# Optimization experiments

Measured on AMD Instinct MI355X. Metric: run time of the kernel, lower is better.

The kernel has to match this reference:

```python
"""One inference step of a hybrid diffusion / flow-matching backbone (DEPTH layers).

Each layer uses the same weights for context and latent tokens and has two sub-layers.

Sub-layer 1 is an adaLN-modulated sandwich-RMSNorm around three parallel token mixers,
all fed by one combined input projection:
  A) order-2 Hyena long convolution: a bidirectional implicit filter applied via FFT,
  B) multi-head latent attention: low-rank KV plus a decoupled rotary key with 2-D axial positions,
  C) short gated convolution: y = B * conv3(C * u).
Each branch is projected to D_MODEL; the branches are merged by per-channel sigmoid gates,
then one output projection is applied.

Sub-layer 2 is an adaLN-modulated sandwich-RMSNorm around a gated ConvFFN
with a depthwise width-3 convolution.

Context tokens are modulated by c_ctx and read only context tokens.
Latent tokens are modulated by c and read latent and context tokens.

Inputs:
  x_prompt  (BATCH, SEQ, D_MODEL)                   context tokens of new requests (group i)
  x_sample  (DEC_BATCH, DEC_SEQ, D_MODEL)           noisy latent tokens on a GRID_W-wide grid (group ii)
  c         (DEC_BATCH, D_MODEL)                    conditioning vectors of group ii
  cache_ckv (DEC_BATCH, DEPTH, PAST_LEN, KV_LORA)   cached RMS-normalised context KV latents
  cache_kpe (DEC_BATCH, DEPTH, PAST_LEN, ROPE_DIM)  cached context decoupled keys (no position)
  c_ctx     (D_MODEL,)                              learned constant conditioning of context tokens
  weights, stacked with a leading DEPTH axis.

Returns (y_prompt, y_sample, new_ckv, new_kpe):
  y_prompt (BATCH, SEQ, D_MODEL)
  y_sample (DEC_BATCH, DEC_SEQ, D_MODEL)
  new_ckv  (BATCH, DEPTH, SEQ, KV_LORA)
  new_kpe  (BATCH, DEPTH, SEQ, ROPE_DIM)
"""
import math
import jax, jax.numpy as jnp
from jax import lax

D_MODEL = 2048
BATCH = 16
SEQ = 256
DEPTH = 2
DEC_BATCH = 8
DEC_SEQ = 2048
PAST_LEN = 512

GRID_W = 64
D_A = D_MODEL // 2
EMB_DIM = 33
N_BANDS = (EMB_DIM - 1) // 2
FILTER_FF = 64
DECAY_TARGET = 1e-2
FAST_DECAY_PCT = 0.3
SLOW_DECAY_PCT = 1.5
MAX_DECAY = math.log(DECAY_TARGET) / FAST_DECAY_PCT
MIN_DECAY = math.log(DECAY_TARGET) / SLOW_DECAY_PCT
N_HEADS = 8
QK_NOPE = 128
ROPE_DIM = 64
V_DIM = 128
Q_LORA = D_MODEL // 4
KV_LORA = D_MODEL // 8
D_B = N_HEADS * V_DIM
ROPE_THETA = 10000.0
ROPE_HALF = ROPE_DIM // 2
AXIS_PAIRS = ROPE_HALF // 2
ATTN_SCALE = (QK_NOPE + ROPE_DIM) ** -0.5
Q_BLOCK = 128
D_C = D_MODEL // 2
D_FF = 5632
EPS = 1e-6
N_IN = 3 * D_A + Q_LORA + KV_LORA + ROPE_DIM + 3 * D_C + 3 * D_MODEL
SPLIT_IDX = (3 * D_A,
             3 * D_A + Q_LORA,
             3 * D_A + Q_LORA + KV_LORA,
             3 * D_A + Q_LORA + KV_LORA + ROPE_DIM,
             3 * D_A + Q_LORA + KV_LORA + ROPE_DIM + 3 * D_C)


def rmsnorm(x, g):
    xf = x.astype(jnp.float32)
    y = xf * lax.rsqrt(jnp.mean(xf * xf, axis=-1, keepdims=True) + EPS)
    return y.astype(x.dtype) * g


def dwconv3(x, w):
    xp = jnp.pad(x, ((0, 0), (1, 1), (0, 0)))
    return xp[:, :-2] * w[0] + x * w[1] + xp[:, 2:] * w[2]


def axial_rope(L):
    rows = L // GRID_W
    row = jnp.repeat(jnp.arange(rows, dtype=jnp.float32), GRID_W)
    col = jnp.tile(jnp.arange(GRID_W, dtype=jnp.float32), rows)
    inv = ROPE_THETA ** (-jnp.arange(AXIS_PAIRS, dtype=jnp.float32) / AXIS_PAIRS)
    ang = jnp.concatenate([row[:, None] * inv, col[:, None] * inv], axis=-1)
    return jnp.cos(ang), jnp.sin(ang)


def apply_rope(x, cos, sin):
    cos = cos.astype(x.dtype)
    sin = sin.astype(x.dtype)
    x1, x2 = x[..., :ROPE_HALF], x[..., ROPE_HALF:]
    return jnp.concatenate([x1 * cos - x2 * sin, x1 * sin + x2 * cos], axis=-1)


def hyena_filter(L, lp):
    f32 = jnp.float32
    t_idx = jnp.arange(L, dtype=f32)
    t_norm = t_idx / max(L - 1, 1)
    w = 2.0 * math.pi * t_idx / L
    bands = jnp.linspace(1e-4, N_BANDS - 1, N_BANDS, dtype=f32)
    ang = w[:, None] * bands[None, :]
    z = jnp.concatenate([t_norm[:, None], jnp.cos(ang), -jnp.sin(ang)], axis=-1)
    freq = lp['hy_f_freq'].astype(f32)
    hdn = jnp.sin(freq[0] * (z @ lp['hy_f_w1'].astype(f32) + lp['hy_f_b1'].astype(f32)))
    hdn = jnp.sin(freq[1] * (hdn @ lp['hy_f_w2'].astype(f32) + lp['hy_f_b2'].astype(f32)))
    hf = hdn @ lp['hy_f_w3'].astype(f32) + lp['hy_f_b3'].astype(f32)
    deltas = jnp.abs(jnp.linspace(MIN_DECAY, MAX_DECAY, D_A, dtype=f32))
    window = jnp.exp(-t_norm[:, None] * deltas[None, :])
    hf = hf * jnp.concatenate([window, window], axis=-1)
    h_fwd, h_bwd = hf[:, :D_A], hf[:, D_A:]
    k = jnp.concatenate([h_fwd, jnp.zeros((1, D_A), f32), h_bwd[:0:-1]], axis=0)
    return k / jnp.sum(jnp.abs(k), axis=0, keepdims=True)


def long_conv(u, k):
    L = u.shape[1]
    uf = jnp.fft.rfft(u.astype(jnp.float32), n=2 * L, axis=1)
    kf = jnp.fft.rfft(k, n=2 * L, axis=0)
    y = jnp.fft.irfft(uf * kf[None], n=2 * L, axis=1)[:, :L]
    return y.astype(u.dtype)


def mla_attend(q_lat, q_pe, keys_c, keys_pe):
    B, Lq, H, C = q_lat.shape
    nb = Lq // Q_BLOCK
    qlb = q_lat.reshape(B, nb, Q_BLOCK, H, C).swapaxes(0, 1)
    qpb = q_pe.reshape(B, nb, Q_BLOCK, H, ROPE_DIM).swapaxes(0, 1)

    def block(args):
        ql, qp = args
        s = (jnp.einsum('bqhc,bkc->bhqk', ql, keys_c)
             + jnp.einsum('bqhr,bkr->bhqk', qp, keys_pe)).astype(jnp.float32) * ATTN_SCALE
        p = jax.nn.softmax(s, axis=-1).astype(keys_c.dtype)
        return jnp.einsum('bhqk,bkc->bqhc', p, keys_c)

    out = lax.map(block, (qlb, qpb))
    return out.swapaxes(0, 1).reshape(B, Lq, H, C)


def token_mix(h, lp, rope, ctx_kv):
    Bsz, L, _ = h.shape
    proj = h @ lp['w_in']
    hy_in, cq, ckv, kpe, sc_in, gates = jnp.split(proj, SPLIT_IDX, axis=-1)
    hy = dwconv3(hy_in, lp['hy_conv_w']) + lp['hy_conv_b']
    x0, x1, v = jnp.split(hy, 3, axis=-1)
    zz = x1 * v
    y_a = x0 * (long_conv(zz, hyena_filter(L, lp)) + zz * lp['hy_bias'])
    q = (rmsnorm(cq, lp['q_norm']) @ lp['w_uq']).reshape(Bsz, L, N_HEADS, QK_NOPE + ROPE_DIM)
    q_nope, q_pe = q[..., :QK_NOPE], q[..., QK_NOPE:]
    ckv_n = rmsnorm(ckv, lp['kv_norm'])
    if rope is not None:
        cos, sin = rope
        q_pe = apply_rope(q_pe, cos[:, None, :], sin[:, None, :])
        kpe_r = apply_rope(kpe, cos, sin)
    else:
        kpe_r = kpe
    if ctx_kv is not None:
        keys_c = jnp.concatenate([ckv_n, ctx_kv[0]], axis=1)
        keys_pe = jnp.concatenate([kpe_r, ctx_kv[1]], axis=1)
    else:
        keys_c, keys_pe = ckv_n, kpe_r
    w_ukv = lp['w_ukv'].reshape(KV_LORA, N_HEADS, QK_NOPE + V_DIM)
    q_lat = jnp.einsum('blhn,chn->blhc', q_nope, w_ukv[..., :QK_NOPE])
    o_lat = mla_attend(q_lat, q_pe, keys_c, keys_pe)
    y_b = jnp.einsum('blhc,chv->blhv', o_lat, w_ukv[..., QK_NOPE:]).reshape(Bsz, L, D_B)
    b_g, c_g, u = jnp.split(sc_in, 3, axis=-1)
    y_c = b_g * dwconv3(c_g * u, lp['sc_conv_w'])
    g_a, g_b, g_c = jnp.split(gates, 3, axis=-1)
    m = (jax.nn.sigmoid(g_a) * (y_a @ lp['w_br_a'])
         + jax.nn.sigmoid(g_b) * (y_b @ lp['w_br_b'])
         + jax.nn.sigmoid(g_c) * (y_c @ lp['w_br_c']))
    return m @ lp['w_o'], (ckv_n, kpe)


def conv_ffn(h, lp):
    uu = dwconv3(h @ lp['ffn_up'], lp['ffn_conv_w']) + lp['ffn_conv_b']
    g, v = jnp.split(uu, 2, axis=-1)
    return (jax.nn.silu(g) * v) @ lp['ffn_down']


def trunk_layer(x, cvec, lp, rope, ctx_kv):
    mod = jax.nn.silu(cvec) @ lp['ada_w'] + lp['ada_b']
    sh1, sc1, g1, sh2, sc2, g2 = jnp.split(mod[:, None, :], 6, axis=-1)
    h = rmsnorm(x, lp['norm_mix_pre']) * (1.0 + sc1) + sh1
    o, kv = token_mix(h, lp, rope, ctx_kv)
    x = x + g1 * rmsnorm(o, lp['norm_mix_post'])
    h = rmsnorm(x, lp['norm_ffn_pre']) * (1.0 + sc2) + sh2
    x = x + g2 * rmsnorm(conv_ffn(h, lp), lp['norm_ffn_post'])
    return x, kv


def setup_inputs(seed: int = 0) -> dict:
    key = jax.random.key(seed)
    ks = iter(jax.random.split(key, 64))

    def nrm(shape, scale):
        return jax.random.normal(next(ks), shape, jnp.float32) * scale

    def gain(shape):
        return 1.0 + nrm(shape, 0.05)

    return {
        'x_prompt': nrm((BATCH, SEQ, D_MODEL), 1.0),
        'x_sample': nrm((DEC_BATCH, DEC_SEQ, D_MODEL), 1.0),
        'c': nrm((DEC_BATCH, D_MODEL), 1.0),
        'cache_ckv': nrm((DEC_BATCH, DEPTH, PAST_LEN, KV_LORA), 1.0),
        'cache_kpe': nrm((DEC_BATCH, DEPTH, PAST_LEN, ROPE_DIM), 1.0),
        'c_ctx': nrm((D_MODEL,), 1.0),
        'ada_w': nrm((DEPTH, D_MODEL, 6 * D_MODEL), 0.5 * D_MODEL ** -0.5),
        'ada_b': nrm((DEPTH, 6 * D_MODEL), 0.01),
        'norm_mix_pre': gain((DEPTH, D_MODEL)),
        'norm_mix_post': gain((DEPTH, D_MODEL)),
        'norm_ffn_pre': gain((DEPTH, D_MODEL)),
        'norm_ffn_post': gain((DEPTH, D_MODEL)),
        'w_in': nrm((DEPTH, D_MODEL, N_IN), D_MODEL ** -0.5),
        'hy_conv_w': nrm((DEPTH, 3, 3 * D_A), 3 ** -0.5),
        'hy_conv_b': nrm((DEPTH, 3 * D_A), 0.01),
        'hy_f_w1': nrm((DEPTH, EMB_DIM, FILTER_FF), EMB_DIM ** -0.5),
        'hy_f_b1': nrm((DEPTH, FILTER_FF), 0.01),
        'hy_f_w2': nrm((DEPTH, FILTER_FF, FILTER_FF), FILTER_FF ** -0.5),
        'hy_f_b2': nrm((DEPTH, FILTER_FF), 0.01),
        'hy_f_w3': nrm((DEPTH, FILTER_FF, 2 * D_A), FILTER_FF ** -0.5),
        'hy_f_b3': nrm((DEPTH, 2 * D_A), 0.01),
        'hy_f_freq': gain((DEPTH, 2, FILTER_FF)),
        'hy_bias': nrm((DEPTH, D_A), 0.1),
        'q_norm': gain((DEPTH, Q_LORA)),
        'kv_norm': gain((DEPTH, KV_LORA)),
        'w_uq': nrm((DEPTH, Q_LORA, N_HEADS * (QK_NOPE + ROPE_DIM)), Q_LORA ** -0.5),
        'w_ukv': nrm((DEPTH, KV_LORA, N_HEADS * (QK_NOPE + V_DIM)), KV_LORA ** -0.5),
        'sc_conv_w': nrm((DEPTH, 3, D_C), 3 ** -0.5),
        'w_br_a': nrm((DEPTH, D_A, D_MODEL), D_A ** -0.5),
        'w_br_b': nrm((DEPTH, D_B, D_MODEL), D_B ** -0.5),
        'w_br_c': nrm((DEPTH, D_C, D_MODEL), D_C ** -0.5),
        'w_o': nrm((DEPTH, D_MODEL, D_MODEL), D_MODEL ** -0.5),
        'ffn_up': nrm((DEPTH, D_MODEL, 2 * D_FF), D_MODEL ** -0.5),
        'ffn_conv_w': nrm((DEPTH, 3, 2 * D_FF), 3 ** -0.5),
        'ffn_conv_b': nrm((DEPTH, 2 * D_FF), 0.01),
        'ffn_down': nrm((DEPTH, D_FF, D_MODEL), D_FF ** -0.5),
    }


def reference(x_prompt, x_sample, c, cache_ckv, cache_kpe, c_ctx, ada_w, ada_b,
              norm_mix_pre, norm_mix_post, norm_ffn_pre, norm_ffn_post, w_in,
              hy_conv_w, hy_conv_b, hy_f_w1, hy_f_b1, hy_f_w2, hy_f_b2, hy_f_w3, hy_f_b3,
              hy_f_freq, hy_bias, q_norm, kv_norm, w_uq, w_ukv, sc_conv_w,
              w_br_a, w_br_b, w_br_c, w_o, ffn_up, ffn_conv_w, ffn_conv_b, ffn_down):
    rope = axial_rope(x_sample.shape[1])
    xp, xs = x_prompt, x_sample
    ckv_list, kpe_list = [], []
    for l in range(DEPTH):
        lp = dict(ada_w=ada_w[l], ada_b=ada_b[l],
                  norm_mix_pre=norm_mix_pre[l], norm_mix_post=norm_mix_post[l],
                  norm_ffn_pre=norm_ffn_pre[l], norm_ffn_post=norm_ffn_post[l],
                  w_in=w_in[l], hy_conv_w=hy_conv_w[l], hy_conv_b=hy_conv_b[l],
                  hy_f_w1=hy_f_w1[l], hy_f_b1=hy_f_b1[l], hy_f_w2=hy_f_w2[l], hy_f_b2=hy_f_b2[l],
                  hy_f_w3=hy_f_w3[l], hy_f_b3=hy_f_b3[l], hy_f_freq=hy_f_freq[l], hy_bias=hy_bias[l],
                  q_norm=q_norm[l], kv_norm=kv_norm[l], w_uq=w_uq[l], w_ukv=w_ukv[l],
                  sc_conv_w=sc_conv_w[l], w_br_a=w_br_a[l], w_br_b=w_br_b[l], w_br_c=w_br_c[l],
                  w_o=w_o[l], ffn_up=ffn_up[l], ffn_conv_w=ffn_conv_w[l], ffn_conv_b=ffn_conv_b[l],
                  ffn_down=ffn_down[l])
        xp, (ckv_l, kpe_l) = trunk_layer(xp, c_ctx[None, :], lp, None, None)
        ckv_list.append(ckv_l)
        kpe_list.append(kpe_l)
        xs, _ = trunk_layer(xs, c, lp, rope, (cache_ckv[:, l], cache_kpe[:, l]))
    new_ckv = jnp.stack(ckv_list, axis=1)
    new_kpe = jnp.stack(kpe_list, axis=1)
    return (xp, xs, new_ckv, new_kpe)
```

## Files before the change

### kernel.hip

```cpp
#include <hip/hip_runtime.h>
#include <hip/hip_cooperative_groups.h>
#include <cstdio>
namespace cg = cooperative_groups;

#define LAS __attribute__((address_space(3)))
typedef unsigned short bf16_t;
typedef short bf16x8 __attribute__((ext_vector_type(8)));
typedef float f32x4 __attribute__((ext_vector_type(4)));
typedef float f32x16 __attribute__((ext_vector_type(16)));
typedef unsigned u32x4 __attribute__((ext_vector_type(4)));
typedef unsigned u32x2 __attribute__((ext_vector_type(2)));

constexpr int DM = 2048, MP = 4096, MS = 16384, MT = 20480, NLAYER = 2;
constexpr int LP = 256, LS = 2048, BP = 16, BS = 8, PAST = 512, LKS = 2560;
constexpr int NIN = 13120, NGATE0 = 6976, PA_LD = 7168, GATE_LD = 6144;
constexpr int DFF = 5632, UU_LD = 11264;
constexpr int KROWS = 24576;
constexpr int NTHREADS = 512;
constexpr int LDS_BYTES = 131072 + 16;

enum { I_XP = 0, I_XS, I_C, I_CCKV, I_CKPE, I_CCTX, I_ADAW, I_ADAB, I_NMPRE, I_NMPOST, I_NFPRE, I_NFPOST, I_WIN, I_HCW, I_HCB,
       I_FW1, I_FB1, I_FW2, I_FB2, I_FW3, I_FB3, I_FFREQ, I_HBIAS, I_QN, I_KVN, I_WUQ, I_WUKV, I_SCW, I_WBRA, I_WBRB, I_WBRC,
       I_WO, I_FUP, I_FCW, I_FCB, I_FDN, N_INPUTS };

constexpr size_t E_WIN = (size_t)13312 * 2048, E_WUQ = (size_t)1536 * 512, E_WUKV = (size_t)2048 * 256, E_WBR = (size_t)2048 * 1024,
                 E_WO = (size_t)2048 * 2048, E_WUP = (size_t)11264 * 2048, E_WDN = (size_t)2048 * 5632;
constexpr size_t W_IN = 0, W_UQ = W_IN + E_WIN * 2, W_UKV = W_UQ + E_WUQ * 2, W_BRA = W_UKV + E_WUKV * 2, W_BRB = W_BRA + E_WBR * 2,
                 W_BRC = W_BRB + E_WBR * 2, W_O = W_BRC + E_WBR * 2, W_UP = W_O + E_WO * 2, W_DN = W_UP + E_WUP * 2, W_END = W_DN + E_WDN * 2;
constexpr size_t S_MOD = W_END, SZ_MOD = (size_t)NLAYER * 16 * 9 * 12288 * 4;
constexpr size_t S_KTS = S_MOD + SZ_MOD, S_KTP = S_KTS + (size_t)1024 * 4096 * 4, S_PARTS = S_KTP + (size_t)1024 * 512 * 4,
                 S_PARTP = S_PARTS + (size_t)64 * 2048 * 4, S_ROPE = S_PARTP + (size_t)8 * 2048 * 4, S_BAR = S_ROPE + (size_t)2 * 2048 * 32 * 4, S_COMB = S_BAR + 16384, S_END = S_COMB + (size_t)NLAYER * 3 * 9 * 3 * 2048 * 4;
constexpr size_t AR = S_END;
constexpr size_t SZ_H = (size_t)MT * 2048 * 2;
constexpr size_t A_H = AR, A_UU = AR + SZ_H, A_ACT = A_UU + (size_t)MT * UU_LD * 2, AR_END = A_ACT + (size_t)MT * DFF * 2;
constexpr size_t A_PROJA = A_UU;
constexpr size_t A_Q = A_UU, A_KN = A_Q + (size_t)MT * 1536 * 2, A_VT = A_KN + (size_t)KROWS * 1024 * 2, A_YCT = A_VT + (size_t)KROWS * 1024 * 2;
constexpr size_t A_GATES = A_UU, A_M32 = A_GATES + (size_t)MT * GATE_LD * 2, A_MBF = A_H, A_F32 = A_UU;
constexpr size_t A_S = A_M32 + (size_t)MT * 2048 * 4;
constexpr size_t A_ZZT = A_S, A_X0S = A_ZZT + (size_t)MT * 1024 * 2, A_CQN = A_X0S + (size_t)MT * 1024 * 2, A_KEYSC = A_CQN + (size_t)MT * 512 * 2,
                 A_KPER = A_KEYSC + (size_t)KROWS * 256 * 2, A_YC = A_KPER + (size_t)KROWS * 64 * 2, A_YA = A_YC + (size_t)MT * 1024 * 2,
                 A_OATT = A_YA + (size_t)MT * 1024 * 2, A_SEND = A_OATT + (size_t)MT * 1024 * 2;
static_assert(A_SEND <= AR_END, "arena overflow");
static_assert(A_YCT + (size_t)MT * 1024 * 2 <= A_M32, "arena overlap");
constexpr size_t WS_NEED = AR_END;
static_assert(WS_NEED <= 967590400ull, "workspace too large");

struct Params {
    const float* in[N_INPUTS];
    float* out;
    unsigned char* ws;
};

__device__ __forceinline__ unsigned cvt_pk_bf16(float lo, float hi) { unsigned r; asm volatile("v_cvt_pk_bf16_f32 %0, %1, %2" : "=v"(r) : "v"(lo), "v"(hi)); return r; }
__device__ __forceinline__ bf16_t f2bf(float f) { return (bf16_t)(cvt_pk_bf16(f, 0.f) & 0xffffu); }
__device__ __forceinline__ float bf_lo(unsigned w) { return __uint_as_float(w << 16); }
__device__ __forceinline__ float bf_hi(unsigned w) { return __uint_as_float(w & 0xffff0000u); }
__device__ __forceinline__ void unpack8(const u32x4 v, float* f) { f[0] = bf_lo(v.x); f[1] = bf_hi(v.x); f[2] = bf_lo(v.y); f[3] = bf_hi(v.y); f[4] = bf_lo(v.z); f[5] = bf_hi(v.z); f[6] = bf_lo(v.w); f[7] = bf_hi(v.w); }
__device__ __forceinline__ u32x4 pack8(const float* f) { u32x4 r; r.x = cvt_pk_bf16(f[0], f[1]); r.y = cvt_pk_bf16(f[2], f[3]); r.z = cvt_pk_bf16(f[4], f[5]); r.w = cvt_pk_bf16(f[6], f[7]); return r; }
__device__ __forceinline__ float shx(float v, int mask, int lane) { return __int_as_float(__builtin_amdgcn_ds_bpermute((lane ^ mask) << 2, __float_as_int(v))); }
__device__ __forceinline__ float wave_sum(float v, int lane) {
#pragma unroll
    for (int o = 32; o >= 1; o >>= 1) v += shx(v, o, lane);
    return v;
}
__device__ __forceinline__ int otid(int wv) { int t; asm volatile("v_mbcnt_lo_u32_b32 %0, -1, 0\n\tv_mbcnt_hi_u32_b32 %0, -1, %0" : "=v"(t)); return wv * 64 + t; }
__device__ __forceinline__ int obid() { int t = blockIdx.x; asm volatile("" : "+s"(t)); return t; }
__device__ __forceinline__ float sigmoidf_(float x) { return 1.0f / (1.0f + __expf(-x)); }
__device__ __forceinline__ float siluf_(float x) { return x / (1.0f + __expf(-x)); }

namespace pg8 {
constexpr int BM = 256, BK = 64, HALF = 128, HTB = HALF * BK * 2, STAGE_BYTES = 8 * HTB, NXCD = 8, WGM = 8;
__host__ __device__ __forceinline__ int lds_byte(int r, int c) { const int st = (r >> 4) * 2 + (c >> 5), rr = r & 15, cc = c & 31, ob = rr * 64 + cc * 2; return st * 1024 + (ob ^ (((ob >> 9) & 1) << 5)); }
__host__ __device__ __forceinline__ void stage_rc(int b, int& R, int& C) { const int st = b / 1024, sb = b % 1024, swz = sb ^ (((sb >> 9) & 1) << 5); R = (st >> 1) * 16 + swz / 64; C = (st & 1) * 32 + (swz % 64) / 2; }
struct Unit { int pm, pn; };
struct Gemm { const bf16_t* A; const bf16_t* Bt; int M, N, K; };
struct StaticOrder {
    int nM, nN, nwg, G, c;
    __device__ void init(int M, int N, int G_, int c_) { nM = M / BM; nN = N / BM; nwg = nM * nN; G = G_; c = c_; }
    __device__ bool next(int i, Unit& u) const {
        const long L = (long)i * G + c; if (L >= nwg) return false;
        int wgid = (int)L; { const int q = nwg / NXCD, r = nwg % NXCD, xcd = wgid % NXCD, off = wgid / NXCD; wgid = (xcd < r ? xcd * (q + 1) : r * (q + 1) + (xcd - r) * q) + off; }
        const int nig = WGM * nN, gid = wgid / nig, fm = gid * WGM, gsz = (nM - fm) < WGM ? (nM - fm) : WGM;
        u.pm = fm + ((wgid % nig) % gsz); u.pn = (wgid % nig) / gsz; return true;
    }
};
template <class Epi>
__device__ __forceinline__ void gemm_phase(int wv, LAS unsigned char* lds, const Gemm g, const StaticOrder& S, const Epi& E) {
    const int tid = otid(wv), wid = __builtin_amdgcn_readfirstlane(tid >> 6), lane = tid & 63, wr = wid >> 2, wc = wid & 3, fr = lane & 15, fq = lane >> 4;
    const int K = g.K, nt = K / BK;
    unsigned voffA[2];
#pragma unroll
    for (int i = 0; i < 2; ++i) { int R, C; stage_rc(tid * 16 + i * 8192, R, C); voffA[i] = (unsigned)(R * K + C) * 2u; }
    const size_t kstep = (size_t)(BK * 2);
    const size_t hstep = (size_t)HALF * K * 2;
    const size_t tstep = 2 * hstep;
    const unsigned ldsw = (unsigned)wid * 1024u;
    const int aoff = lds_byte(wr * 64 + fr, fq * 8), boff = lds_byte(wc * 32 + fr, fq * 8);
#define PG8_SA(b, h) (((b) * 2 + (h)) * HTB)
#define PG8_SB(b, h) ((4 + (b) * 2 + (h)) * HTB)
#define PG8_STAGE(bufoff, gbase, voff) do { _Pragma("unroll") for (int _i = 0; _i < 2; ++_i) \
        __builtin_amdgcn_global_load_lds((const unsigned*)((const char*)(gbase) + (voff)[_i]), (LAS unsigned*)(lds + (bufoff) + ldsw + _i * 8192), 16, 0, 0); } while (0)
#define PG8_LDA(dst, b, h) do { _Pragma("unroll") for (int m = 0; m < 4; ++m) _Pragma("unroll") for (int k = 0; k < 2; ++k) dst[m][k] = *(const LAS bf16x8*)(lds + PG8_SA(b, h) + aoff + m * 2048 + k * 1024); } while (0)
#define PG8_LDB(dst, b, h) do { _Pragma("unroll") for (int n = 0; n < 2; ++n) _Pragma("unroll") for (int k = 0; k < 2; ++k) dst[n][k] = *(const LAS bf16x8*)(lds + PG8_SB(b, h) + boff + n * 2048 + k * 1024); } while (0)
#define PG8_MMA(ai, bj, At, Bt) do { __builtin_amdgcn_s_setprio(1); _Pragma("unroll") for (int m = 0; m < 4; ++m) _Pragma("unroll") for (int n = 0; n < 2; ++n) _Pragma("unroll") for (int k = 0; k < 2; ++k) \
        acc[ai][bj][m][n] = __builtin_amdgcn_mfma_f32_16x16x32_bf16(Bt[n][k], At[m][k], acc[ai][bj][m][n], 0, 0, 0); __builtin_amdgcn_s_setprio(0); } while (0)
#define PG8_WAIT_V(n) asm volatile("s_waitcnt vmcnt(" #n ")" ::: "memory")
#define PG8_WAIT_L(n) asm volatile("s_waitcnt lgkmcnt(" #n ")" ::: "memory")
#define PG8_BAR __builtin_amdgcn_s_barrier()
#define PG8_SCHED __builtin_amdgcn_sched_barrier(0)
    Unit cur, nxt; int ui = 0;
    if (!S.next(0, cur)) return;
    f32x4 acc[2][2][4][2];
#pragma unroll
    for (int a = 0; a < 2; ++a)
#pragma unroll
        for (int b = 0; b < 2; ++b)
#pragma unroll
            for (int m = 0; m < 4; ++m)
#pragma unroll
                for (int n = 0; n < 2; ++n) acc[a][b][m][n] = (f32x4){0.f, 0.f, 0.f, 0.f};
    bf16x8 At[4][2], B0[2][2], B1[2][2];
    const char* cA = (const char*)g.A + (size_t)cur.pm * tstep; const char* cB = (const char*)g.Bt + (size_t)cur.pn * tstep;
    PG8_STAGE(PG8_SB(0, 0), cB, voffA); PG8_STAGE(PG8_SA(0, 0), cA, voffA); PG8_STAGE(PG8_SB(0, 1), cB + hstep, voffA); PG8_STAGE(PG8_SA(0, 1), cA + hstep, voffA);
    if (wr == 1) PG8_BAR;
    PG8_WAIT_V(4); PG8_BAR;
    PG8_STAGE(PG8_SB(1, 0), cB + kstep, voffA); PG8_STAGE(PG8_SA(1, 0), cA + kstep, voffA); PG8_STAGE(PG8_SB(1, 1), cB + hstep + kstep, voffA);
    PG8_WAIT_V(6); PG8_BAR;
    for (;;) {
        const bool has_next = S.next(ui + 1, nxt);
        const char* nA = has_next ? (const char*)g.A + (size_t)nxt.pm * tstep : cA; const char* nB = has_next ? (const char*)g.Bt + (size_t)nxt.pn * tstep : cB;
        for (int t = 0; t < nt; t += 2) {
            const bool last = (t == nt - 2);
            const char* a1 = cA + (size_t)(t + 1) * kstep;
            const char* a2 = last ? nA : cA + (size_t)(t + 2) * kstep; const char* b2 = last ? nB : cB + (size_t)(t + 2) * kstep;
            const char* a3 = a2 + kstep; const char* b3 = b2 + kstep;
            PG8_LDB(B0, 0, 0); PG8_SCHED; PG8_LDA(At, 0, 0); PG8_STAGE(PG8_SA(1, 1), a1 + hstep, voffA);
            PG8_WAIT_L(8); PG8_BAR; PG8_WAIT_L(0); PG8_MMA(0, 0, At, B0); PG8_BAR; PG8_SCHED;
            PG8_LDB(B1, 0, 1); PG8_STAGE(PG8_SB(0, 0), b2, voffA);
            PG8_BAR; PG8_WAIT_L(0); PG8_MMA(0, 1, At, B1); PG8_BAR;
            PG8_LDA(At, 0, 1); PG8_STAGE(PG8_SA(0, 0), a2, voffA);
            PG8_BAR; PG8_WAIT_L(0); PG8_MMA(1, 0, At, B0); PG8_BAR; PG8_SCHED;
            PG8_STAGE(PG8_SB(0, 1), b2 + hstep, voffA);
            PG8_WAIT_V(6); PG8_BAR; PG8_MMA(1, 1, At, B1); PG8_BAR;
            PG8_LDB(B0, 1, 0); PG8_SCHED; PG8_LDA(At, 1, 0); PG8_STAGE(PG8_SA(0, 1), a2 + hstep, voffA);
            PG8_WAIT_L(8); PG8_BAR; PG8_WAIT_L(0); PG8_MMA(0, 0, At, B0); PG8_BAR; PG8_SCHED;
            PG8_LDB(B1, 1, 1); PG8_STAGE(PG8_SB(1, 0), b3, voffA);
            PG8_BAR; PG8_WAIT_L(0); PG8_MMA(0, 1, At, B1); PG8_BAR;
            PG8_LDA(At, 1, 1); PG8_STAGE(PG8_SA(1, 0), a3, voffA);
            PG8_BAR; PG8_WAIT_L(0); PG8_MMA(1, 0, At, B0); PG8_BAR; PG8_SCHED;
            PG8_STAGE(PG8_SB(1, 1), b3 + hstep, voffA);
            PG8_WAIT_V(6); PG8_BAR; PG8_MMA(1, 1, At, B1); PG8_BAR;
        }
        { const int t2 = otid(wv); const int l2 = t2 & 63, w2 = __builtin_amdgcn_readfirstlane(t2 >> 6); E(acc, cur, w2 >> 2, w2 & 3, l2 & 15, l2 >> 4); }
        if (!has_next) break;
#pragma unroll
        for (int a = 0; a < 2; ++a)
#pragma unroll
            for (int b = 0; b < 2; ++b)
#pragma unroll
                for (int m = 0; m < 4; ++m)
#pragma unroll
                    for (int n = 0; n < 2; ++n) acc[a][b][m][n] = (f32x4){0.f, 0.f, 0.f, 0.f};
        cur = nxt; cA = nA; cB = nB; ++ui;
    }
    PG8_WAIT_V(0);
    if (wr == 0) PG8_BAR;
    PG8_BAR;
#undef PG8_SA
#undef PG8_SB
#undef PG8_STAGE
#undef PG8_LDA
#undef PG8_LDB
#undef PG8_MMA
#undef PG8_WAIT_V
#undef PG8_WAIT_L
#undef PG8_BAR
#undef PG8_SCHED
}

struct EpiBf16 {
    bf16_t* O; int ldc;
    __device__ __forceinline__ void operator()(const f32x4 (&acc)[2][2][4][2], const Unit& u, int wr, int wc, int fr, int fq) const {
        const int row0 = u.pm * BM + wr * 64 + fr, col0 = u.pn * BM + wc * 32 + 4 * fq;
#pragma unroll
        for (int ai = 0; ai < 2; ++ai)
#pragma unroll
            for (int m = 0; m < 4; ++m) { bf16_t* rowp = O + (size_t)(row0 + ai * HALF + m * 16) * ldc + col0;
#pragma unroll
                for (int bj = 0; bj < 2; ++bj)
#pragma unroll
                    for (int n = 0; n < 2; ++n) { const f32x4 v = acc[ai][bj][m][n]; u32x2 w; w.x = cvt_pk_bf16(v[0], v[1]); w.y = cvt_pk_bf16(v[2], v[3]); *(u32x2*)(rowp + bj * HALF + n * 16) = w; } }
    }
};
struct EpiF32 {
    float* C; int ldc;
    __device__ __forceinline__ void operator()(const f32x4 (&acc)[2][2][4][2], const Unit& u, int wr, int wc, int fr, int fq) const {
        const int row0 = u.pm * BM + wr * 64 + fr, col0 = u.pn * BM + wc * 32 + 4 * fq;
#pragma unroll
        for (int ai = 0; ai < 2; ++ai)
#pragma unroll
            for (int m = 0; m < 4; ++m) { float* rowp = C + (size_t)(row0 + ai * HALF + m * 16) * ldc + col0;
#pragma unroll
                for (int bj = 0; bj < 2; ++bj)
#pragma unroll
                    for (int n = 0; n < 2; ++n) *(f32x4*)(rowp + bj * HALF + n * 16) = acc[ai][bj][m][n]; }
    }
};
struct EpiVT {
    bf16_t* VTs; bf16_t* VTp;
    __device__ __forceinline__ void operator()(const f32x4 (&acc)[2][2][4][2], const Unit& u, int wr, int wc, int fr, int fq) const {
        const int KR0 = u.pn * BM;
        bf16_t* vt; int Lk;
        if (KR0 < BS * LKS) { const int b = KR0 / LKS; Lk = LKS; vt = VTs + (size_t)b * 1024 * LKS + (KR0 - b * LKS); }
        else { const int b = (KR0 - BS * LKS) >> 8; Lk = LP; vt = VTp + (size_t)b * 1024 * LP; }
        const int row0 = u.pm * BM + wr * 64 + fr, col0 = wc * 32 + 4 * fq;
#pragma unroll
        for (int ai = 0; ai < 2; ++ai)
#pragma unroll
            for (int m = 0; m < 4; ++m) { bf16_t* rowp = vt + (size_t)(row0 + ai * HALF + m * 16) * Lk + col0;
#pragma unroll
                for (int bj = 0; bj < 2; ++bj)
#pragma unroll
                    for (int n = 0; n < 2; ++n) { const f32x4 v = acc[ai][bj][m][n]; u32x2 w; w.x = cvt_pk_bf16(v[0], v[1]); w.y = cvt_pk_bf16(v[2], v[3]); *(u32x2*)(rowp + bj * HALF + n * 16) = w; } }
    }
};
template <int P> struct EpiGate {
    const bf16_t* gates; float* m32; bf16_t* mbf;
    __device__ __forceinline__ void operator()(const f32x4 (&acc)[2][2][4][2], const Unit& u, int wr, int wc, int fr, int fq) const {
        const int row0 = u.pm * BM + wr * 64 + fr, col0 = u.pn * BM + wc * 32 + 4 * fq;
#pragma unroll
        for (int ai = 0; ai < 2; ++ai)
#pragma unroll
            for (int m = 0; m < 4; ++m) {
                const size_t row = (size_t)(row0 + ai * HALF + m * 16);
#pragma unroll
                for (int bj = 0; bj < 2; ++bj)
#pragma unroll
                    for (int n = 0; n < 2; ++n) {
                        const int col = col0 + bj * HALF + n * 16;
                        const u32x2 gw = *(const u32x2*)(gates + row * GATE_LD + P * 2048 + col);
                        f32x4 v = acc[ai][bj][m][n];
                        v[0] *= sigmoidf_(bf_lo(gw.x)); v[1] *= sigmoidf_(bf_hi(gw.x)); v[2] *= sigmoidf_(bf_lo(gw.y)); v[3] *= sigmoidf_(bf_hi(gw.y));
                        float* mp = m32 + row * 2048 + col;
                        if (P == 0) { *(f32x4*)mp = v; }
                        else if (P == 1) { const f32x4 o = *(const f32x4*)mp; *(f32x4*)mp = o + v; }
                        else { const f32x4 o = *(const f32x4*)mp; v = v + o; u32x2 w; w.x = cvt_pk_bf16(v[0], v[1]); w.y = cvt_pk_bf16(v[2], v[3]); *(u32x2*)(mbf + row * 2048 + col) = w; }
                    }
            }
    }
};
}

template <class Epi>
__device__ __forceinline__ void run_gemm(int wv, LAS unsigned char* lds, const bf16_t* A, const bf16_t* Bt, int M, int N, int K, const Epi& E) {
    pg8::Gemm g; g.A = A; g.Bt = Bt; g.M = M; g.N = N; g.K = K;
    pg8::StaticOrder S; S.init(M, N, (int)gridDim.x, obid());
    pg8::gemm_phase<Epi>(wv, lds, g, S, E);
    __syncthreads();
}

__device__ __forceinline__ void convT(int wv, const float* __restrict__ src, int K, int N, bf16_t* __restrict__ dst, int gate_shift, LAS unsigned char* lds) {
    const int tn = N / 64, tk = K / 64, ntile = tn * tk, tid = otid(wv);
    LAS bf16_t* T = (LAS bf16_t*)lds;
    for (int tile = obid(); tile < ntile; tile += gridDim.x) {
        const int tkk = tile / tn, tnn = tile - tkk * tn, k0 = tkk * 64, n0 = tnn * 64;
        const int kk = tid >> 4, n4 = (tid & 15) * 4;
#pragma unroll
        for (int half = 0; half < 2; ++half) {
            const int k = kk + half * 32;
            const f32x4 v = *(const f32x4*)(src + (size_t)(k0 + k) * N + n0 + n4);
#pragma unroll
            for (int i = 0; i < 4; ++i) T[(n4 + i) * 72 + k] = f2bf(v[i]);
        }
        __syncthreads();
        const int n = tid >> 3, kc = (tid & 7) * 8;
        int nd = n0 + n; if (gate_shift == 1 && nd >= NGATE0) nd += 192; if (gate_shift == 2) { const int hd = nd >> 8, wi = nd & 255; nd = (wi < 128) ? hd * 128 + wi : 1024 + hd * 128 + (wi - 128); }
        *(u32x4*)(dst + (size_t)nd * K + k0 + kc) = *(const LAS u32x4*)(T + n * 72 + kc);
        __syncthreads();
    }
}

__device__ __forceinline__ void ada_phase(int wv, const Params& p, LAS unsigned char* lds) {
    LAS float* sl = (LAS float*)lds;
    float* mod = (float*)(p.ws + S_MOD);
    const int tid = otid(wv);
    for (int u = obid(); u < NLAYER * 6 * 16; u += gridDim.x) {
        const int l = u / 96, r = u % 96, cb = r % 6, kc = r / 6, k0 = kc * 128;
        for (int i = tid; i < 9 * 128; i += NTHREADS) { const int v = i >> 7, k = i & 127; const float x = (v == 0) ? p.in[I_CCTX][k0 + k] : p.in[I_C][(v - 1) * DM + k0 + k]; sl[i] = siluf_(x); }
        __syncthreads();
        const int col = cb * 2048 + tid * 4;
        f32x4 acc[9];
#pragma unroll
        for (int i = 0; i < 9; ++i) acc[i] = (f32x4){0.f, 0.f, 0.f, 0.f};
        const float* wp = p.in[I_ADAW] + ((size_t)l * DM + k0) * 12288 + col;
#pragma unroll 8
        for (int k = 0; k < 128; ++k) {
            const f32x4 w = *(const f32x4*)(wp + (size_t)k * 12288);
#pragma unroll
            for (int i = 0; i < 9; ++i) acc[i] += sl[i * 128 + k] * w;
        }
#pragma unroll
        for (int i = 0; i < 9; ++i) *(f32x4*)(mod + ((size_t)(l * 16 + kc) * 9 + i) * 12288 + col) = acc[i];
        __syncthreads();
    }
}

__device__ __forceinline__ void filter_phase(int wv, const Params& p, int l, LAS unsigned char* lds) {
    LAS float* z = (LAS float*)lds;
    LAS float* H1 = z + 32 * 33;
    LAS float* H2 = H1 + 32 * 64;
    const int tid = otid(wv);
    const float* w1 = p.in[I_FW1] + (size_t)l * 33 * 64; const float* b1 = p.in[I_FB1] + l * 64;
    const float* w2 = p.in[I_FW2] + (size_t)l * 64 * 64; const float* b2 = p.in[I_FB2] + l * 64;
    const float* w3 = p.in[I_FW3] + (size_t)l * 64 * 2048; const float* b3 = p.in[I_FB3] + l * 2048;
    const float* fq = p.in[I_FFREQ] + l * 128;
    for (int u = obid(); u < 72; u += gridDim.x) {
        const int g = (u < 64) ? 1 : 0; const int tc = g ? u : u - 64; const int L = g ? LS : LP; const int t0 = tc * 32;
        float* kT = (float*)(p.ws + (g ? S_KTS : S_KTP)); float* part = (float*)(p.ws + (g ? S_PARTS : S_PARTP));
        for (int i = tid; i < 32 * 33; i += NTHREADS) {
            const int t = i / 33, e = i - t * 33; const float tf = (float)(t0 + t);
            float v;
            if (e == 0) v = tf / (float)(L - 1);
            else { const int k = (e - 1) & 15; const float band = 1e-4f + (float)k * ((15.0f - 1e-4f) / 15.0f); const float w = (6.283185307179586f * tf) / (float)L; const float ang = w * band;
                   v = (e <= 16) ? cosf(ang) : -sinf(ang); }
            z[i] = v;
        }
        __syncthreads();
        for (int i = tid; i < 32 * 64; i += NTHREADS) {
            const int t = i >> 6, j = i & 63; float s = b1[j];
            for (int e = 0; e < 33; ++e) s += z[t * 33 + e] * w1[e * 64 + j];
            H1[i] = sinf(fq[j] * s);
        }
        __syncthreads();
        for (int i = tid; i < 32 * 64; i += NTHREADS) {
            const int t = i >> 6, j = i & 63; float s = b2[j];
            for (int e = 0; e < 64; ++e) s += H1[t * 64 + e] * w2[e * 64 + j];
            H2[i] = sinf(fq[64 + j] * s);
        }
        __syncthreads();
        const int c = tid * 4;
        const f32x4 bias = *(const f32x4*)(b3 + c);
        f32x4 delta;
#pragma unroll
        for (int j = 0; j < 4; ++j) { const int d = (c + j) & 1023; const float mn = -3.0701134573253945f, mx = -15.350567286626973f; delta[j] = fabsf(mn + (float)d * ((mx - mn) / 1023.0f)); }
        f32x4 psum = (f32x4){0.f, 0.f, 0.f, 0.f};
        for (int tb = 0; tb < 4; ++tb) {
            f32x4 acc[8];
#pragma unroll
            for (int i = 0; i < 8; ++i) acc[i] = bias;
            for (int k = 0; k < 64; ++k) {
                const f32x4 w = *(const f32x4*)(w3 + (size_t)k * 2048 + c);
#pragma unroll
                for (int i = 0; i < 8; ++i) acc[i] += H2[(tb * 8 + i) * 64 + k] * w;
            }
#pragma unroll
            for (int i = 0; i < 8; ++i) {
                const int t = t0 + tb * 8 + i; const float tn = (float)t / (float)(L - 1);
#pragma unroll
                for (int j = 0; j < 4; ++j) {
                    const float v = acc[i][j] * __expf(-tn * delta[j]);
                    const int cc = c + j;
                    if (cc < 1024) { kT[(size_t)cc * (2 * L) + t] = v; psum[j] += fabsf(v); }
                    else { const int d = cc - 1024; if (t == 0) kT[(size_t)d * (2 * L) + L] = 0.f; else { kT[(size_t)d * (2 * L) + 2 * L - t] = v; psum[j] += fabsf(v); } }
                }
            }
        }
        *(f32x4*)(part + (size_t)tc * 2048 + c) = psum;
        __syncthreads();
    }
}

__device__ __forceinline__ void row_sel(const Params& p, int l, int mode, int& l2, int& shi, int& sci, const float*& prew, bool& wh, int& gi, const float*& pw) {
    wh = true;
    if (mode == 0) { l2 = l; shi = 0; sci = 1; prew = p.in[I_NMPRE] + l * DM; }
    else if (mode == 1) { l2 = l; shi = 3; sci = 4; prew = p.in[I_NFPRE] + l * DM; }
    else { l2 = l + 1; shi = 0; sci = 1; wh = (l + 1 < NLAYER); if (!wh) l2 = l; prew = p.in[I_NMPRE] + l2 * DM; }
    gi = (mode == 1) ? 2 : 5;
    pw = p.in[mode == 1 ? I_NMPOST : I_NFPOST] + l * DM;
}
__device__ __forceinline__ void comb_phase(int wv, const Params& p) {
    const int tid = otid(wv);
    const float* mod = (const float*)(p.ws + S_MOD); float* comb = (float*)(p.ws + S_COMB);
    for (int idx = obid() * NTHREADS + tid; idx < NLAYER * 3 * 9 * 2048; idx += gridDim.x * NTHREADS) {
        const int c = idx & 2047, q = idx >> 11, mi = q % 9, q2 = q / 9, mode = q2 % 3, l = q2 / 3;
        int l2, shi, sci, gi; const float* prew; const float* pw; bool wh;
        row_sel(p, l, mode, l2, shi, sci, prew, wh, gi, pw);
        float g = 0.f, sc = 0.f, sh = 0.f;
        for (int kc = 0; kc < 16; ++kc) {
            g += mod[((size_t)(l * 16 + kc) * 9 + mi) * 12288 + gi * 2048 + c];
            sc += mod[((size_t)(l2 * 16 + kc) * 9 + mi) * 12288 + sci * 2048 + c];
            sh += mod[((size_t)(l2 * 16 + kc) * 9 + mi) * 12288 + shi * 2048 + c];
        }
        g += p.in[I_ADAB][(size_t)l * 12288 + gi * 2048 + c];
        sc += p.in[I_ADAB][(size_t)l2 * 12288 + sci * 2048 + c];
        sh += p.in[I_ADAB][(size_t)l2 * 12288 + shi * 2048 + c];
        float* o = comb + (size_t)q * 3 * 2048 + c;
        o[0] = g * pw[c]; o[2048] = prew[c] * (1.0f + sc); o[4096] = sh;
    }
}
__device__ __forceinline__ void row_phase(int wv, const Params& p, int l, int mode) {
    const int tid = otid(wv); const int wave = obid() * 8 + (tid >> 6), nw = gridDim.x * 8, lane = tid & 63;
    float* X = p.out;
    bf16_t* H = (bf16_t*)(p.ws + A_H);
    const bool wh = !(mode == 2 && l + 1 >= NLAYER);
    const int rows_per = (MT + nw - 1) / nw;
    for (int rr = 0; rr < rows_per; ++rr) {
        const int row = wave * rows_per + rr;
        if (row >= MT) break;
        const int mi = row < MP ? 0 : 1 + ((row - MP) >> 11);
        const float* cb = (const float*)(p.ws + S_COMB) + (size_t)((l * 3 + mode) * 9 + mi) * 3 * 2048 + lane * 4;
        f32x4 x[8];
        const float* xs = (mode == 0) ? (row < MP ? p.in[I_XP] + (size_t)row * DM : p.in[I_XS] + (size_t)(row - MP) * DM) : X + (size_t)row * DM;
#pragma unroll
        for (int i = 0; i < 8; ++i) x[i] = *(const f32x4*)(xs + i * 256 + lane * 4);
        if (mode != 0) {
            const bf16_t* o = (const bf16_t*)(p.ws + (mode == 1 ? A_M32 : A_F32)) + (size_t)row * DM;
            u32x2 ow[8]; float ss = 0.f;
#pragma unroll
            for (int i = 0; i < 8; ++i) { ow[i] = *(const u32x2*)(o + i * 256 + lane * 4); const float a = bf_lo(ow[i].x), b = bf_hi(ow[i].x), c = bf_lo(ow[i].y), d = bf_hi(ow[i].y); ss += a * a + b * b + c * c + d * d; }
            ss = wave_sum(ss, lane);
            const float rstd = rsqrtf(ss * (1.0f / DM) + 1e-6f);
#pragma unroll
            for (int i = 0; i < 8; ++i) { const f32x4 ov = (f32x4){bf_lo(ow[i].x), bf_hi(ow[i].x), bf_lo(ow[i].y), bf_hi(ow[i].y)}; x[i] += *(const f32x4*)(cb + i * 256) * (ov * rstd); }
        }
#pragma unroll
        for (int i = 0; i < 8; ++i) *(f32x4*)(X + (size_t)row * DM + i * 256 + lane * 4) = x[i];
        if (wh) {
            float ss = 0.f;
#pragma unroll
            for (int i = 0; i < 8; ++i) ss += x[i][0] * x[i][0] + x[i][1] * x[i][1] + x[i][2] * x[i][2] + x[i][3] * x[i][3];
            ss = wave_sum(ss, lane);
            const float rstd = rsqrtf(ss * (1.0f / DM) + 1e-6f);
#pragma unroll
            for (int i = 0; i < 8; ++i) {
                const f32x4 hv = (x[i] * rstd) * *(const f32x4*)(cb + 2048 + i * 256) + *(const f32x4*)(cb + 4096 + i * 256);
                u32x2 o; o.x = cvt_pk_bf16(hv[0], hv[1]); o.y = cvt_pk_bf16(hv[2], hv[3]);
                *(u32x2*)(H + (size_t)row * DM + i * 256 + lane * 4) = o;
            }
        }
    }
}

__device__ __forceinline__ void rope_table_phase(int wv, const Params& p) {
    float* C = (float*)(p.ws + S_ROPE); float* Sn = C + 2048 * 32;
    const int tid = otid(wv);
    for (int idx = obid() * NTHREADS + tid; idx < 2048 * 32; idx += gridDim.x * NTHREADS) {
        const int t = idx >> 5, i = idx & 31, k = i & 15;
        const float inv = exp2f(-(float)k * 0.8304820237218406f);
        const float pos = (i < 16) ? (float)(t >> 6) : (float)(t & 63);
        const float ang = pos * inv; C[idx] = cosf(ang); Sn[idx] = sinf(ang);
    }
}
__device__ __forceinline__ void e2_phase(int wv, const Params& p, int l, LAS unsigned char* lds) {
    const bf16_t* PA = (const bf16_t*)(p.ws + A_PROJA);
    const int tid = otid(wv), lane = tid & 63;
    {
        bf16_t* CQN = (bf16_t*)(p.ws + A_CQN); bf16_t* KC = (bf16_t*)(p.ws + A_KEYSC); bf16_t* KP = (bf16_t*)(p.ws + A_KPER);
        float* out_ckv = p.out + (size_t)MT * DM; float* out_kpe = out_ckv + (size_t)BP * NLAYER * LP * 256;
        const int wave = obid() * 8 + (tid >> 6), nw = gridDim.x * 8;
        for (int row = wave; row < MT + BS * PAST; row += nw) {
            if (row < MT) {
                const bf16_t* pr = PA + (size_t)row * PA_LD;
                { const u32x4 v = *(const u32x4*)(pr + 3072 + lane * 8); float f[8]; unpack8(v, f); float ss = 0.f;
#pragma unroll
                  for (int j = 0; j < 8; ++j) ss += f[j] * f[j];
                  ss = wave_sum(ss, lane); const float rstd = rsqrtf(ss * (1.0f / 512.0f) + 1e-6f);
                  const float* qn = p.in[I_QN] + l * 512 + lane * 8;
#pragma unroll
                  for (int j = 0; j < 8; ++j) f[j] = f[j] * rstd * qn[j];
                  *(u32x4*)(CQN + (size_t)row * 512 + lane * 8) = pack8(f); }
                int KR, t; const bool isp = row < MP; int b;
                if (isp) { b = row >> 8; t = row & 255; KR = BS * LKS + row; } else { const int r2 = row - MP; b = r2 >> 11; t = r2 & 2047; KR = b * LKS + t; }
                { const u32x2 v = *(const u32x2*)(pr + 3584 + lane * 4); float f[4] = {bf_lo(v.x), bf_hi(v.x), bf_lo(v.y), bf_hi(v.y)};
                  float ss = f[0] * f[0] + f[1] * f[1] + f[2] * f[2] + f[3] * f[3]; ss = wave_sum(ss, lane); const float rstd = rsqrtf(ss * (1.0f / 256.0f) + 1e-6f);
                  const float* kn = p.in[I_KVN] + l * 256 + lane * 4;
#pragma unroll
                  for (int j = 0; j < 4; ++j) f[j] = f[j] * rstd * kn[j];
                  if (isp) *(f32x4*)(out_ckv + ((size_t)(b * NLAYER + l) * LP + t) * 256 + lane * 4) = (f32x4){f[0], f[1], f[2], f[3]};
                  u32x2 w; w.x = cvt_pk_bf16(f[0], f[1]); w.y = cvt_pk_bf16(f[2], f[3]); *(u32x2*)(KC + (size_t)KR * 256 + lane * 4) = w; }
                { const float v = __uint_as_float(((unsigned)pr[3840 + lane]) << 16);
                  float o = v;
                  if (isp) out_kpe[((size_t)(b * NLAYER + l) * LP + t) * 64 + lane] = v;
                  else { const float pv = shx(v, 32, lane); const float* rc = (const float*)(p.ws + S_ROPE); const float cs = rc[t * 32 + (lane & 31)], sn = rc[2048 * 32 + t * 32 + (lane & 31)]; o = (lane < 32) ? (v * cs - pv * sn) : (pv * sn + v * cs); }
                  KP[(size_t)KR * 64 + lane] = f2bf(o); }
            } else {
                const int r2 = row - MT, b = r2 >> 9, j = r2 & 511; const int KR = b * LKS + LS + j;
                const float* cc = p.in[I_CCKV] + ((size_t)(b * NLAYER + l) * PAST + j) * 256 + lane * 4;
                const f32x4 v = *(const f32x4*)cc; u32x2 w; w.x = cvt_pk_bf16(v[0], v[1]); w.y = cvt_pk_bf16(v[2], v[3]); *(u32x2*)(KC + (size_t)KR * 256 + lane * 4) = w;
                KP[(size_t)KR * 64 + lane] = f2bf(p.in[I_CKPE][((size_t)(b * NLAYER + l) * PAST + j) * 64 + lane]);
            }
        }
    }
    {
        bf16_t* YC = (bf16_t*)(p.ws + A_YC); const float* scw = p.in[I_SCW] + (size_t)l * 3 * 1024;
        for (int it = obid() * NTHREADS + tid; it < (MT / 4) * 128; it += gridDim.x * NTHREADS) {
            const int ch = it >> 7, d0 = (it & 127) * 8, row0 = ch * 4;
            const int t0 = row0 < MP ? (row0 & 255) : ((row0 - MP) & 2047); const int L = row0 < MP ? LP : LS;
            float w0[8], w1[8], w2[8];
            { const f32x4 a = *(const f32x4*)(scw + d0), b = *(const f32x4*)(scw + d0 + 4), c = *(const f32x4*)(scw + 1024 + d0), d = *(const f32x4*)(scw + 1024 + d0 + 4),
                          e2 = *(const f32x4*)(scw + 2048 + d0), f = *(const f32x4*)(scw + 2048 + d0 + 4);
#pragma unroll
              for (int j = 0; j < 4; ++j) { w0[j] = a[j]; w0[4 + j] = b[j]; w1[j] = c[j]; w1[4 + j] = d[j]; w2[j] = e2[j]; w2[4 + j] = f[j]; } }
            const bf16_t* pr = PA + (size_t)row0 * PA_LD;
            float pp[8], pc[8], pn[8];
#pragma unroll
            for (int j = 0; j < 8; ++j) pp[j] = 0.f;
            if (t0 > 0) { float cg[8], uu[8]; unpack8(*(const u32x4*)(pr - PA_LD + 4928 + d0), cg); unpack8(*(const u32x4*)(pr - PA_LD + 5952 + d0), uu);
#pragma unroll
                for (int j = 0; j < 8; ++j) pp[j] = cg[j] * uu[j]; }
            { float cg[8], uu[8]; unpack8(*(const u32x4*)(pr + 4928 + d0), cg); unpack8(*(const u32x4*)(pr + 5952 + d0), uu);
#pragma unroll
              for (int j = 0; j < 8; ++j) pc[j] = cg[j] * uu[j]; }
#pragma unroll
            for (int i = 0; i < 4; ++i) {
#pragma unroll
                for (int j = 0; j < 8; ++j) pn[j] = 0.f;
                if (t0 + i + 1 < L) { float cg[8], uu[8]; unpack8(*(const u32x4*)(pr + (size_t)(i + 1) * PA_LD + 4928 + d0), cg); unpack8(*(const u32x4*)(pr + (size_t)(i + 1) * PA_LD + 5952 + d0), uu);
#pragma unroll
                    for (int j = 0; j < 8; ++j) pn[j] = cg[j] * uu[j]; }
                float bg[8], o[8]; unpack8(*(const u32x4*)(pr + (size_t)i * PA_LD + 3904 + d0), bg);
#pragma unroll
                for (int j = 0; j < 8; ++j) { o[j] = bg[j] * (w0[j] * pp[j] + w1[j] * pc[j] + w2[j] * pn[j]); pp[j] = pc[j]; pc[j] = pn[j]; }
                *(u32x4*)(YC + (size_t)(row0 + i) * 1024 + d0) = pack8(o);
            }
        }
    }
    {
        bf16_t* X0S = (bf16_t*)(p.ws + A_X0S); bf16_t* ZZT = (bf16_t*)(p.ws + A_ZZT);
        const float* hw = p.in[I_HCW] + (size_t)l * 3 * 3072; const float* hb = p.in[I_HCB] + (size_t)l * 3072;
        LAS bf16_t* zt = (LAS bf16_t*)lds;
        for (int u = obid(); u < (MT / 256) * 16; u += gridDim.x) {
            const int rt = u >> 4, dt = u & 15; const int row0 = rt * 256;
            const int dg = tid & 7, rb = tid >> 3, d0 = dt * 64 + dg * 8; const int rowb = row0 + rb * 4;
            const int L = row0 < MP ? LP : LS; const int tb = (row0 < MP ? (row0 & 255) : ((row0 - MP) & 2047)) + rb * 4;
            float wgt[3][3][8], bs[3][8];
#pragma unroll
            for (int g = 0; g < 3; ++g) {
#pragma unroll
                for (int o = 0; o < 3; ++o) { const f32x4 a = *(const f32x4*)(hw + o * 3072 + g * 1024 + d0), b = *(const f32x4*)(hw + o * 3072 + g * 1024 + d0 + 4);
#pragma unroll
                    for (int j = 0; j < 4; ++j) { wgt[g][o][j] = a[j]; wgt[g][o][4 + j] = b[j]; } }
                const f32x4 a = *(const f32x4*)(hb + g * 1024 + d0), b = *(const f32x4*)(hb + g * 1024 + d0 + 4);
#pragma unroll
                for (int j = 0; j < 4; ++j) { bs[g][j] = a[j]; bs[g][4 + j] = b[j]; }
            }
            const bf16_t* pr = PA + (size_t)rowb * PA_LD + d0;
            u32x4 wp[3], wc[3], wn[3];
#pragma unroll
            for (int g = 0; g < 3; ++g) { wp[g] = (u32x4){0u, 0u, 0u, 0u}; if (tb > 0) wp[g] = *(const u32x4*)(pr - PA_LD + g * 1024); wc[g] = *(const u32x4*)(pr + g * 1024); }
#pragma unroll
            for (int i = 0; i < 4; ++i) {
#pragma unroll
                for (int g = 0; g < 3; ++g) { wn[g] = (u32x4){0u, 0u, 0u, 0u}; if (tb + i + 1 < L) wn[g] = *(const u32x4*)(pr + (size_t)(i + 1) * PA_LD + g * 1024); }
                float hv[3][8];
#pragma unroll
                for (int g = 0; g < 3; ++g) { float a[8], b[8], c[8]; unpack8(wp[g], a); unpack8(wc[g], b); unpack8(wn[g], c);
#pragma unroll
                    for (int j = 0; j < 8; ++j) hv[g][j] = bs[g][j] + wgt[g][0][j] * a[j] + wgt[g][1][j] * b[j] + wgt[g][2][j] * c[j];
                    wp[g] = wc[g]; wc[g] = wn[g]; }
                *(u32x4*)(X0S + (size_t)(rowb + i) * 1024 + d0) = pack8(hv[0]);
#pragma unroll
                for (int j = 0; j < 8; ++j) zt[(dg * 8 + j) * 264 + rb * 4 + i] = f2bf(hv[1][j] * hv[2][j]);
            }
            __syncthreads();
#pragma unroll
            for (int i = 0; i < 4; ++i) {
                const int chunk = tid + i * NTHREADS; const int dl = chunk >> 5, tch = chunk & 31; const int d = dt * 64 + dl;
                size_t base; int t0;
                if (row0 < MP) { const int b = row0 >> 8; t0 = 0; base = ((size_t)b * 1024 + d) * LP; }
                else { const int r2 = row0 - MP; const int b = r2 >> 11; t0 = r2 & 2047; base = (size_t)BP * 1024 * LP + ((size_t)b * 1024 + d) * LS; }
                *(u32x4*)(ZZT + base + t0 + tch * 8) = *(const LAS u32x4*)(zt + dl * 264 + tch * 8);
            }
            __syncthreads();
        }
    }
}

__device__ __forceinline__ void conv_phase(int wv, const Params& p, int l, LAS unsigned char* lds) {
    const int tid = otid(wv), wid = tid >> 6, lane = tid & 63, r = lane & 31, hh = lane >> 5;
    const bf16_t* ZZT = (const bf16_t*)(p.ws + A_ZZT); bf16_t* YCT = (bf16_t*)(p.ws + A_YCT);
    const float* hbias = p.in[I_HBIAS] + l * 1024;
    for (int u = obid(); u < 2048; u += gridDim.x) {
        const int g = (u < 1024) ? 1 : 0, d = u & 1023;
        const int L = g ? LS : LP, B = g ? BS : BP, L2 = 2 * L, NB = L / 32, NI = 32 / B, NT = NB / NI, lgB = g ? 3 : 4;
        const float* kT = (const float*)(p.ws + (g ? S_KTS : S_KTP)) + (size_t)d * L2;
        const float* part = (const float*)(p.ws + (g ? S_PARTS : S_PARTP));
        const int NU = g ? 64 : 8;
        float tot = 0.f;
        for (int i = 0; i < NU; ++i) tot += part[i * 2048 + d] + part[i * 2048 + 1024 + d];
        const float scale = 1.0f / tot; const float bias = hbias[d];
        LAS bf16_t* cp = (LAS bf16_t*)lds;
        LAS bf16_t* zz = (LAS bf16_t*)(lds + 65536);
        for (int idx = tid; idx < 8 * L2; idx += NTHREADS) {
            const int c = idx / L2, m = idx - c * L2; const int rpos = (m + c) & (L2 - 1); const int n = (L2 - rpos) & (L2 - 1);
            float v = kT[n] * scale; if (n == 0) v += bias;
            cp[idx] = f2bf(v);
        }
        const size_t zbase = g ? (size_t)BP * 1024 * LP : 0;
        for (int ch = tid; ch < B * L / 8; ch += NTHREADS) {
            const int b = ch / (L / 8), s8 = ch - b * (L / 8);
            *(LAS u32x4*)(zz + b * L + s8 * 8) = *(const u32x4*)(ZZT + zbase + ((size_t)b * 1024 + d) * L + s8 * 8);
        }
        __syncthreads();
        const int Iloc = r >> lgB, b = r & (B - 1);
        for (int nt = wid; nt < NT; nt += 8) {
            const int I0 = nt * NI;
            f32x16 acc;
#pragma unroll
            for (int i = 0; i < 16; ++i) acc[i] = 0.f;
            for (int dl = I0 - (NB - 1); dl <= I0 + NI - 1; ++dl) {
                const int J = I0 + Iloc - dl; const bool valid = (J >= 0) && (J < NB);
#pragma unroll
                for (int ks = 0; ks < 2; ++ks) {
                    const int i0 = (16 * ks + 8 * hh - 32 * dl - r) & (L2 - 1); const int c = i0 & 7, q = i0 >> 3;
                    const bf16x8 Af = *(const LAS bf16x8*)(cp + c * L2 + q * 8);
                    bf16x8 Bf = (bf16x8){0, 0, 0, 0, 0, 0, 0, 0};
                    if (valid) Bf = *(const LAS bf16x8*)(zz + b * L + 32 * J + 16 * ks + 8 * hh);
                    acc = __builtin_amdgcn_mfma_f32_32x32x16_bf16(Af, Bf, acc, 0, 0, 0);
                }
            }
            const int I = I0 + Iloc;
            bf16_t* op = YCT + zbase + ((size_t)b * 1024 + d) * L + 32 * I + 4 * hh;
#pragma unroll
            for (int g4 = 0; g4 < 4; ++g4) { u32x2 w; w.x = cvt_pk_bf16(acc[4 * g4], acc[4 * g4 + 1]); w.y = cvt_pk_bf16(acc[4 * g4 + 2], acc[4 * g4 + 3]); *(u32x2*)(op + 8 * g4) = w; }
        }
        __syncthreads();
    }
}

__device__ __forceinline__ void e3b_phase(int wv, const Params& p, LAS unsigned char* lds) {
    const int tid = otid(wv);
    const bf16_t* X0S = (const bf16_t*)(p.ws + A_X0S); const bf16_t* YCT = (const bf16_t*)(p.ws + A_YCT); bf16_t* YA = (bf16_t*)(p.ws + A_YA);
    LAS bf16_t* yt = (LAS bf16_t*)lds;
    for (int u = obid(); u < (MT / 64) * 16; u += gridDim.x) {
        const int rt = u >> 4, dt = u & 15; const int row0 = rt * 64;
        {
            const int dl = tid >> 3, tch = tid & 7; const int d = dt * 64 + dl;
            size_t base; int t0;
            if (row0 < MP) { const int b = row0 >> 8; t0 = row0 & 255; base = ((size_t)b * 1024 + d) * LP; }
            else { const int r2 = row0 - MP; const int b = r2 >> 11; t0 = r2 & 2047; base = (size_t)BP * 1024 * LP + ((size_t)b * 1024 + d) * LS; }
            const u32x4 v = *(const u32x4*)(YCT + base + t0 + tch * 8);
            const unsigned w[4] = {v.x, v.y, v.z, v.w};
#pragma unroll
            for (int j = 0; j < 4; ++j) { yt[(tch * 8 + 2 * j) * 72 + dl] = (bf16_t)(w[j] & 0xffffu); yt[(tch * 8 + 2 * j + 1) * 72 + dl] = (bf16_t)(w[j] >> 16); }
        }
        __syncthreads();
        {
            const int tl = tid >> 3, dg = tid & 7; const int row = row0 + tl, d0 = dt * 64 + dg * 8;
            float a[8], b[8]; unpack8(*(const LAS u32x4*)(yt + tl * 72 + dg * 8), a); unpack8(*(const u32x4*)(X0S + (size_t)row * 1024 + d0), b);
#pragma unroll
            for (int j = 0; j < 8; ++j) a[j] *= b[j];
            *(u32x4*)(YA + (size_t)row * 1024 + d0) = pack8(a);
        }
        __syncthreads();
    }
}

__device__ __forceinline__ void attn_phase(int wv, const Params& p, LAS unsigned char* lds) {
    const bf16_t* Q = (const bf16_t*)(p.ws + A_Q); const bf16_t* KN = (const bf16_t*)(p.ws + A_KN); const bf16_t* KP = (const bf16_t*)(p.ws + A_KPER);
    const bf16_t* VT = (const bf16_t*)(p.ws + A_VT); bf16_t* O = (bf16_t*)(p.ws + A_OATT);
    LAS unsigned char* Ks = lds;
    LAS unsigned char* Vs = lds + 64 * 400;
    const float sc2 = 0.07216878364870322f * 1.4426950408889634f;
    for (int u = obid(); u < 512 + 128; u += gridDim.x) {
        const int tid = otid(wv), wid = tid >> 6, lane = tid & 63, r = lane & 31, hh = lane >> 5;
        int b, h, row0, Lk, KR0; size_t vtb; bool samp;
        if (u < 512) { samp = true; b = u >> 6; h = (u >> 3) & 7; const int qb = u & 7; row0 = MP + b * LS + qb * 256; Lk = LKS; KR0 = b * LKS; vtb = (size_t)(b * 8 + h) * 128 * LKS; }
        else { samp = false; const int u2 = u - 512; b = u2 >> 3; h = u2 & 7; row0 = b * LP; Lk = LP; KR0 = BS * LKS + b * LP; vtb = (size_t)BS * 8 * 128 * LKS + (size_t)(b * 8 + h) * 128 * LP; }
        const int qrow = row0 + wid * 32 + r;
        bf16x8 qf[12];
        {
            const bf16_t* qp = Q + (size_t)qrow * 1536 + h * 192 + 8 * hh;
            u32x4 qv[12];
#pragma unroll
            for (int s = 0; s < 12; ++s) qv[s] = *(const u32x4*)(qp + 16 * s);
            if (samp) {
                const int t = (qrow - MP) & 2047;
#pragma unroll
                for (int s2 = 0; s2 < 2; ++s2) {
                    float x1[8], x2[8]; unpack8(qv[8 + s2], x1); unpack8(qv[10 + s2], x2);
                    const float* rc = (const float*)(p.ws + S_ROPE) + t * 32 + 16 * s2 + 8 * hh;
                    const f32x4 c0 = *(const f32x4*)rc, c1 = *(const f32x4*)(rc + 4), s0 = *(const f32x4*)(rc + 2048 * 32), s1 = *(const f32x4*)(rc + 2048 * 32 + 4);
#pragma unroll
                    for (int j = 0; j < 8; ++j) { const float cs = (j < 4) ? c0[j & 3] : c1[j & 3], sn = (j < 4) ? s0[j & 3] : s1[j & 3]; const float a = x1[j], c = x2[j]; x1[j] = a * cs - c * sn; x2[j] = a * sn + c * cs; }
                    qv[8 + s2] = pack8(x1); qv[10 + s2] = pack8(x2);
                }
            }
#pragma unroll
            for (int s = 0; s < 12; ++s) qf[s] = __builtin_bit_cast(bf16x8, qv[s]);
        }
        f32x16 oacc[4];
#pragma unroll
        for (int ct = 0; ct < 4; ++ct)
#pragma unroll
            for (int i = 0; i < 16; ++i) oacc[ct][i] = 0.f;
        float mrun = -1e30f, lrun = 0.f;
        const int nkt = Lk / 64;
        u32x4 kst[3], vst[2];
#pragma unroll
        for (int i = 0; i < 3; ++i) { const int ck = tid + i * NTHREADS; const int key = ck / 24, part = ck - key * 24;
            kst[i] = (part < 16) ? *(const u32x4*)(KN + (size_t)(KR0 + key) * 1024 + h * 128 + part * 8) : *(const u32x4*)(KP + (size_t)(KR0 + key) * 64 + (part - 16) * 8); }
#pragma unroll
        for (int i = 0; i < 2; ++i) { const int cv = tid + i * NTHREADS; const int v = cv >> 3, kc = cv & 7; vst[i] = *(const u32x4*)(VT + vtb + (size_t)v * Lk + kc * 8); }
        for (int kt = 0; kt < nkt; ++kt) {
            __syncthreads();
#pragma unroll
            for (int i = 0; i < 3; ++i) { const int ck = tid + i * NTHREADS; const int key = ck / 24, part = ck - key * 24; *(LAS u32x4*)(Ks + key * 400 + part * 16) = kst[i]; }
#pragma unroll
            for (int i = 0; i < 2; ++i) { const int cv = tid + i * NTHREADS; const int v = cv >> 3, kc = cv & 7; *(LAS u32x4*)(Vs + v * 144 + kc * 16) = vst[i]; }
            __syncthreads();
            if (kt + 1 < nkt) {
                const int k0 = (kt + 1) * 64;
#pragma unroll
                for (int i = 0; i < 3; ++i) { const int ck = tid + i * NTHREADS; const int key = ck / 24, part = ck - key * 24;
                    kst[i] = (part < 16) ? *(const u32x4*)(KN + (size_t)(KR0 + k0 + key) * 1024 + h * 128 + part * 8) : *(const u32x4*)(KP + (size_t)(KR0 + k0 + key) * 64 + (part - 16) * 8); }
#pragma unroll
                for (int i = 0; i < 2; ++i) { const int cv = tid + i * NTHREADS; const int v = cv >> 3, kc = cv & 7; vst[i] = *(const u32x4*)(VT + vtb + (size_t)v * Lk + k0 + kc * 8); }
            }
            f32x16 sacc[2];
#pragma unroll
            for (int kk = 0; kk < 2; ++kk) {
#pragma unroll
                for (int i = 0; i < 16; ++i) sacc[kk][i] = 0.f;
#pragma unroll
                for (int s = 0; s < 12; ++s) {
                    const bf16x8 kf = *(const LAS bf16x8*)(Ks + (32 * kk + r) * 400 + (16 * s + 8 * hh) * 2);
                    sacc[kk] = __builtin_amdgcn_mfma_f32_32x32x16_bf16(kf, qf[s], sacc[kk], 0, 0, 0);
                }
            }
            float mx = sacc[0][0];
#pragma unroll
            for (int kk = 0; kk < 2; ++kk)
#pragma unroll
                for (int i = 0; i < 16; ++i) mx = fmaxf(mx, sacc[kk][i]);
            mx = fmaxf(mx, shx(mx, 32, lane));
            const float mnew = fmaxf(mrun, mx);
            const float alpha = __builtin_amdgcn_exp2f((mrun - mnew) * sc2);
            mrun = mnew;
            float ps = 0.f;
#pragma unroll
            for (int kk = 0; kk < 2; ++kk)
#pragma unroll
                for (int i = 0; i < 16; ++i) { const float pv = __builtin_amdgcn_exp2f((sacc[kk][i] - mnew) * sc2); sacc[kk][i] = pv; ps += pv; }
            lrun = lrun * alpha + ps;
#pragma unroll
            for (int ct = 0; ct < 4; ++ct)
#pragma unroll
                for (int i = 0; i < 16; ++i) oacc[ct][i] *= alpha;
#pragma unroll
            for (int ks = 0; ks < 4; ++ks) {
                const int kk = ks >> 1, s2 = ks & 1;
                u32x4 pw;
                pw.x = cvt_pk_bf16(sacc[kk][8 * s2 + 0], sacc[kk][8 * s2 + 1]); pw.y = cvt_pk_bf16(sacc[kk][8 * s2 + 2], sacc[kk][8 * s2 + 3]);
                pw.z = cvt_pk_bf16(sacc[kk][8 * s2 + 4], sacc[kk][8 * s2 + 5]); pw.w = cvt_pk_bf16(sacc[kk][8 * s2 + 6], sacc[kk][8 * s2 + 7]);
                const bf16x8 pf = __builtin_bit_cast(bf16x8, pw);
#pragma unroll
                for (int ct = 0; ct < 4; ++ct) {
                    const LAS unsigned char* vp = Vs + (32 * ct + r) * 144 + (32 * kk + 16 * s2 + 4 * hh) * 2;
                    const u32x2 lo = *(const LAS u32x2*)vp, hi = *(const LAS u32x2*)(vp + 16);
                    u32x4 vw; vw.x = lo.x; vw.y = lo.y; vw.z = hi.x; vw.w = hi.y;
                    oacc[ct] = __builtin_amdgcn_mfma_f32_32x32x16_bf16(__builtin_bit_cast(bf16x8, vw), pf, oacc[ct], 0, 0, 0);
                }
            }
        }
        lrun += shx(lrun, 32, lane);
        const float invl = 1.0f / lrun;
        const int tid2 = otid(wv); const int qrow2 = row0 + (tid2 >> 6) * 32 + (tid2 & 31);
        bf16_t* op = O + (size_t)qrow2 * 1024 + h * 128 + 4 * ((tid2 >> 5) & 1);
#pragma unroll
        for (int ct = 0; ct < 4; ++ct)
#pragma unroll
            for (int g4 = 0; g4 < 4; ++g4) {
                u32x2 w; w.x = cvt_pk_bf16(oacc[ct][4 * g4] * invl, oacc[ct][4 * g4 + 1] * invl); w.y = cvt_pk_bf16(oacc[ct][4 * g4 + 2] * invl, oacc[ct][4 * g4 + 3] * invl);
                *(u32x2*)(op + 32 * ct + 8 * g4) = w;
            }
        __syncthreads();
    }
}

__device__ __forceinline__ void e9_phase(int wv, const Params& p, int l) {
    const bf16_t* UU = (const bf16_t*)(p.ws + A_UU); bf16_t* ACT = (bf16_t*)(p.ws + A_ACT);
    const float* cw = p.in[I_FCW] + (size_t)l * 3 * UU_LD; const float* cb = p.in[I_FCB] + (size_t)l * UU_LD;
    const int tid9 = otid(wv);
    constexpr int RC = 16, NCG = DFF / 8;
    for (int it = obid() * NTHREADS + tid9; it < (MT / RC) * NCG; it += gridDim.x * NTHREADS) {
        const int ch = it / NCG, c0 = (it - ch * NCG) * 8, row0 = ch * RC;
        const int t0 = row0 < MP ? (row0 & 255) : ((row0 - MP) & 2047); const int L = row0 < MP ? LP : LS;
        float wg[3][8], wx[3][8], bg[8], bx[8];
#pragma unroll
        for (int o = 0; o < 3; ++o) { const f32x4 a = *(const f32x4*)(cw + o * UU_LD + c0), b = *(const f32x4*)(cw + o * UU_LD + c0 + 4), c = *(const f32x4*)(cw + o * UU_LD + DFF + c0), d = *(const f32x4*)(cw + o * UU_LD + DFF + c0 + 4);
#pragma unroll
            for (int j = 0; j < 4; ++j) { wg[o][j] = a[j]; wg[o][4 + j] = b[j]; wx[o][j] = c[j]; wx[o][4 + j] = d[j]; } }
        { const f32x4 a = *(const f32x4*)(cb + c0), b = *(const f32x4*)(cb + c0 + 4), c = *(const f32x4*)(cb + DFF + c0), d = *(const f32x4*)(cb + DFF + c0 + 4);
#pragma unroll
          for (int j = 0; j < 4; ++j) { bg[j] = a[j]; bg[4 + j] = b[j]; bx[j] = c[j]; bx[4 + j] = d[j]; } }
        const bf16_t* pr = UU + (size_t)row0 * UU_LD + c0;
        u32x4 gp = (u32x4){0u, 0u, 0u, 0u}, xp = gp, gc, xc, gn, xn;
        if (t0 > 0) { gp = *(const u32x4*)(pr - UU_LD); xp = *(const u32x4*)(pr - UU_LD + DFF); }
        gc = *(const u32x4*)pr; xc = *(const u32x4*)(pr + DFF);
#pragma unroll 4
        for (int i = 0; i < RC; ++i) {
            gn = (u32x4){0u, 0u, 0u, 0u}; xn = gn;
            if (t0 + i + 1 < L) { gn = *(const u32x4*)(pr + (size_t)(i + 1) * UU_LD); xn = *(const u32x4*)(pr + (size_t)(i + 1) * UU_LD + DFF); }
            float a[8], b[8], c[8], ga[8], va[8];
            unpack8(gp, a); unpack8(gc, b); unpack8(gn, c);
#pragma unroll
            for (int j = 0; j < 8; ++j) ga[j] = bg[j] + wg[0][j] * a[j] + wg[1][j] * b[j] + wg[2][j] * c[j];
            unpack8(xp, a); unpack8(xc, b); unpack8(xn, c);
#pragma unroll
            for (int j = 0; j < 8; ++j) va[j] = bx[j] + wx[0][j] * a[j] + wx[1][j] * b[j] + wx[2][j] * c[j];
#pragma unroll
            for (int j = 0; j < 8; ++j) ga[j] = siluf_(ga[j]) * va[j];
            *(u32x4*)(ACT + (size_t)(row0 + i) * DFF + c0) = pack8(ga);
            gp = gc; gc = gn; xp = xc; xc = xn;
        }
    }
}

__device__ __forceinline__ void convert_layer(int wv, const Params& p, int l, LAS unsigned char* lds) {
    unsigned char* ws = p.ws;
    convT(wv, p.in[I_WIN] + (size_t)l * DM * NIN, DM, NIN, (bf16_t*)(ws + W_IN), 1, lds);
    convT(wv, p.in[I_WUQ] + (size_t)l * 512 * 1536, 512, 1536, (bf16_t*)(ws + W_UQ), 0, lds);
    convT(wv, p.in[I_WUKV] + (size_t)l * 256 * 2048, 256, 2048, (bf16_t*)(ws + W_UKV), 2, lds);
    convT(wv, p.in[I_WBRA] + (size_t)l * 1024 * 2048, 1024, 2048, (bf16_t*)(ws + W_BRA), 0, lds);
    convT(wv, p.in[I_WBRB] + (size_t)l * 1024 * 2048, 1024, 2048, (bf16_t*)(ws + W_BRB), 0, lds);
    convT(wv, p.in[I_WBRC] + (size_t)l * 1024 * 2048, 1024, 2048, (bf16_t*)(ws + W_BRC), 0, lds);
    convT(wv, p.in[I_WO] + (size_t)l * 2048 * 2048, 2048, 2048, (bf16_t*)(ws + W_O), 0, lds);
    convT(wv, p.in[I_FUP] + (size_t)l * 2048 * UU_LD, 2048, UU_LD, (bf16_t*)(ws + W_UP), 0, lds);
    convT(wv, p.in[I_FDN] + (size_t)l * DFF * 2048, DFF, 2048, (bf16_t*)(ws + W_DN), 0, lds);
}

namespace pg8 {
struct EpiGateRT {
    const bf16_t* gates; float* m32; bf16_t* mbf; int P;
    __device__ __forceinline__ void operator()(const f32x4 (&acc)[2][2][4][2], const Unit& u, int wr, int wc, int fr, int fq) const {
        const int row0 = u.pm * BM + wr * 64 + fr, col0 = u.pn * BM + wc * 32 + 4 * fq;
#pragma unroll
        for (int ai = 0; ai < 2; ++ai)
#pragma unroll
            for (int m = 0; m < 4; ++m) {
                const size_t row = (size_t)(row0 + ai * HALF + m * 16);
#pragma unroll
                for (int bj = 0; bj < 2; ++bj)
#pragma unroll
                    for (int n = 0; n < 2; ++n) {
                        const int col = col0 + bj * HALF + n * 16;
                        const u32x2 gw = *(const u32x2*)(gates + row * GATE_LD + P * 2048 + col);
                        f32x4 v = acc[ai][bj][m][n];
                        v[0] *= sigmoidf_(bf_lo(gw.x)); v[1] *= sigmoidf_(bf_hi(gw.x)); v[2] *= sigmoidf_(bf_lo(gw.y)); v[3] *= sigmoidf_(bf_hi(gw.y));
                        float* mp = m32 + row * 2048 + col;
                        if (P != 0) { const f32x4 o = *(const f32x4*)mp; v = v + o; }
                        if (P != 2) { *(f32x4*)mp = v; }
                        else { u32x2 w; w.x = cvt_pk_bf16(v[0], v[1]); w.y = cvt_pk_bf16(v[2], v[3]); *(u32x2*)(mbf + row * 2048 + col) = w; }
                    }
            }
    }
};
}


#define XB_TMO      128
#define XB_XCNT(j)  (256  + 64 * (j))
#define XB_XSUB(j)  (1280 + 64 * (j))
#define XB_XGEN(j)  (2304 + 64 * (j))
#define XB_TOP      3328
#define XB_TOPGEN   3392
#define XCD_BAR_WORDS 3456
#define XB_SPIN_CAP (1u << 20)
__device__ __forceinline__ unsigned xb_ld(unsigned* p)              { return __hip_atomic_load(p, __ATOMIC_RELAXED, __HIP_MEMORY_SCOPE_AGENT); }
__device__ __forceinline__ unsigned xb_add(unsigned* p, unsigned v) { return __hip_atomic_fetch_add(p, v, __ATOMIC_RELAXED, __HIP_MEMORY_SCOPE_AGENT); }
__device__ __forceinline__ unsigned xb_xcc_id() { return (unsigned)__builtin_amdgcn_s_getreg((3 << 11) | 20) & 0xFu; }
#define XB_SPIN(cond, bar) do { unsigned _sp = 0; while (cond) { __builtin_amdgcn_s_sleep(1); \
    if ((++_sp & 255u) == 0u) { if (xb_ld(&(bar)[XB_TMO])) break; if (_sp > XB_SPIN_CAP) { atomicAdd(&(bar)[XB_TMO], 1u); break; } } } } while (0)
__device__ __forceinline__ void xcd_barrier_complete(unsigned* bar, unsigned x, unsigned& nloc, unsigned& nx) {
    const unsigned G = gridDim.x;
    unsigned sum, cnt, mine, sp = 0u;
    for (;;) {
        sum = 0u; cnt = 0u; mine = 0u;
#pragma unroll
        for (unsigned j = 0; j < 16; ++j) { const unsigned c = xb_ld(&bar[XB_XCNT(j)]); sum += c; cnt += (c > 0u) ? 1u : 0u; mine = (j == x) ? c : mine; }
        if (sum == G) break;
        __builtin_amdgcn_s_sleep(1);
        if ((++sp & 255u) == 0u) { if (xb_ld(&bar[XB_TMO])) break; if (sp > XB_SPIN_CAP) { atomicAdd(&bar[XB_TMO], 1u); break; } }
    }
    nloc = mine > 0u ? mine : 1u; nx = cnt > 0u ? cnt : 1u;
}
__device__ __forceinline__ void xcd_barrier(int wv, unsigned* bar, volatile LAS unsigned* st) {
    asm volatile("s_waitcnt vmcnt(0)" ::: "memory");
    __syncthreads();
    if (otid(wv) == 0) {
        __builtin_amdgcn_s_waitcnt(0);
        const unsigned x = xb_xcc_id();
        unsigned nloc = st[0], nx = st[1];
        if (nloc == 0u) { xcd_barrier_complete(bar, x, nloc, nx); st[0] = nloc; st[1] = nx; }
        const unsigned old = xb_add(&bar[XB_XSUB(x)], 1u);
        const unsigned gen = old / nloc;
        if (old + 1u == (gen + 1u) * nloc) {
            __builtin_amdgcn_fence(__ATOMIC_RELEASE, "agent");
            asm volatile("s_waitcnt vmcnt(0)" ::: "memory");
            const unsigned og = xb_add(&bar[XB_TOP], 1u);
            const unsigned tg = og / nx;
            if (og + 1u == (tg + 1u) * nx) xb_add(&bar[XB_TOPGEN], 1u);
            else XB_SPIN(xb_ld(&bar[XB_TOPGEN]) == tg, bar);
            __builtin_amdgcn_fence(__ATOMIC_ACQUIRE, "agent");
            xb_add(&bar[XB_XGEN(x)], 1u);
            asm volatile("s_waitcnt vmcnt(0)" ::: "memory");
        } else {
            XB_SPIN(xb_ld(&bar[XB_XGEN(x)]) == gen, bar);
            __builtin_amdgcn_fence(__ATOMIC_ACQUIRE, "agent");
            asm volatile("s_waitcnt vmcnt(0)" ::: "memory");
        }
    }
    __syncthreads();
}

#ifndef REP_GEMM
#define REP_GEMM 1
#endif
#ifndef REP_ATTN
#define REP_ATTN 1
#endif
#ifndef REP_CONV
#define REP_CONV 1
#endif
#ifndef REP_ELT
#define REP_ELT 1
#endif
#ifndef REP_CVT
#define REP_CVT 1
#endif
enum { K_G1A = 0, K_E2, K_I3, K_I4, K_G1B, K_G5, K_G6, K_ROW1, K_G8, K_E9, K_G10, K_ROW2, K_PRO, K_ROW0, K_COMB };

__global__ void __launch_bounds__(NTHREADS) fwd_megakernel(Params p) {
    extern __shared__ __attribute__((aligned(16))) unsigned char shm[];
    LAS unsigned char* lds = (LAS unsigned char*)shm;
    cg::grid_group grid = cg::this_grid();
    const int wv = __builtin_amdgcn_readfirstlane((int)(threadIdx.x >> 6));
    volatile LAS unsigned* bst = (volatile LAS unsigned*)(lds + 131072);
    unsigned* bar = (unsigned*)(p.ws + S_BAR);
    if (threadIdx.x == 0) { bst[0] = 0u; bst[1] = 0u; bst[2] = 0u; bst[3] = 0u; (void)xb_add(&bar[XB_XCNT(xb_xcc_id())], 1u); }
    __syncthreads();
#pragma unroll 1
    for (int ph = 0; ph < 3 + 12 * NLAYER; ++ph) {
        int kind, l;
        if (ph == 0) { kind = K_PRO; l = 0; } else if (ph == 1) { kind = K_COMB; l = 0; } else if (ph == 2) { kind = K_ROW0; l = 0; } else { l = (ph - 3) / 12; kind = (ph - 3) - l * 12; }
        unsigned char* ws = p.ws;
        asm volatile("" : "+s"(ws));
        if (kind == K_G1A || kind == K_I3 || kind == K_G1B || kind == K_G8) {
            const bf16_t* A; const bf16_t* Bt; bf16_t* O; int N, K;
            if (kind == K_G1A) { A = (const bf16_t*)(ws + A_H); Bt = (const bf16_t*)(ws + W_IN); O = (bf16_t*)(ws + A_PROJA); N = PA_LD; K = DM; }
            else if (kind == K_I3) { A = (const bf16_t*)(ws + A_CQN); Bt = (const bf16_t*)(ws + W_UQ); O = (bf16_t*)(ws + A_Q); N = 1536; K = 512; }
            else if (kind == K_G1B) { A = (const bf16_t*)(ws + A_H); Bt = (const bf16_t*)(ws + W_IN) + (size_t)PA_LD * DM; O = (bf16_t*)(ws + A_GATES); N = GATE_LD; K = DM; }
            else { A = (const bf16_t*)(ws + A_H); Bt = (const bf16_t*)(ws + W_UP); O = (bf16_t*)(ws + A_UU); N = UU_LD; K = DM; }
            int Mr = MT;
            const int nrep = ((kind == K_I3) ? 2 : 1) * REP_GEMM;
#pragma unroll 1
            for (int rp = 0; rp < nrep; ++rp) {
                if (kind == K_I3 && rp >= REP_GEMM) { A = (const bf16_t*)(ws + A_KEYSC); Bt = (const bf16_t*)(ws + W_UKV); O = (bf16_t*)(ws + A_KN); N = 1024; K = 256; Mr = KROWS; }
                run_gemm(wv, lds, A, Bt, Mr, N, K, pg8::EpiBf16{O, N});
            }
        }
        if (kind == K_I3) {
#pragma unroll 1
            for (int rp = 0; rp < REP_GEMM; ++rp)
            run_gemm(wv, lds, (const bf16_t*)(ws + W_UKV) + (size_t)1024 * 256, (const bf16_t*)(ws + A_KEYSC), 1024, KROWS, 256,
                     pg8::EpiVT{(bf16_t*)(ws + A_VT), (bf16_t*)(ws + A_VT) + (size_t)BS * 8 * 128 * LKS});
#pragma unroll 1
            for (int rp = 0; rp < REP_CONV; ++rp) conv_phase(wv, p, l, lds);
        }
        if (kind == K_I4) {
#pragma unroll 1
            for (int rp = 0; rp < REP_ATTN; ++rp) attn_phase(wv, p, lds);
#pragma unroll 1
            for (int rp = 0; rp < REP_ELT; ++rp) e3b_phase(wv, p, lds); }
        if (kind == K_G5) {
#pragma unroll 1
            for (int P3 = 0; P3 < 3 * REP_GEMM; ++P3) { const int P = P3 % 3;
                const bf16_t* A = (const bf16_t*)(ws + (P == 0 ? A_YA : (P == 1 ? A_OATT : A_YC)));
                const bf16_t* Bt = (const bf16_t*)(ws + (P == 0 ? W_BRA : (P == 1 ? W_BRB : W_BRC)));
                run_gemm(wv, lds, A, Bt, MT, DM, 1024, pg8::EpiGateRT{(const bf16_t*)(ws + A_GATES), (float*)(ws + A_M32), (bf16_t*)(ws + A_MBF), P});
            }
        }
        if (kind == K_G6 || kind == K_G10) {
            const bool g6 = (kind == K_G6);
#pragma unroll 1
            for (int rp = 0; rp < REP_GEMM; ++rp)
            run_gemm(wv, lds, (const bf16_t*)(ws + (g6 ? A_MBF : A_ACT)), (const bf16_t*)(ws + (g6 ? W_O : W_DN)), MT, DM, g6 ? DM : DFF, pg8::EpiBf16{(bf16_t*)(ws + (g6 ? A_M32 : A_F32)), DM});
        }
        if (kind == K_E2) {
#pragma unroll 1
            for (int rp = 0; rp < REP_ELT; ++rp) e2_phase(wv, p, l, lds); }
        if (kind == K_E9) {
#pragma unroll 1
            for (int rp = 0; rp < REP_ELT; ++rp) e9_phase(wv, p, l); }
        if (kind == K_ROW0 || kind == K_ROW1 || kind == K_ROW2) row_phase(wv, p, l, kind == K_ROW0 ? 0 : (kind == K_ROW1 ? 1 : 2));
        if (kind == K_COMB) comb_phase(wv, p);
        if (kind == K_PRO) { ada_phase(wv, p, lds); rope_table_phase(wv, p); }
        if (kind == K_PRO || (kind == K_ROW2 && l + 1 < NLAYER)) { const int ln = (kind == K_PRO) ? 0 : l + 1;
#pragma unroll 1
            for (int rp = 0; rp < REP_CVT; ++rp) { filter_phase(wv, p, ln, lds); convert_layer(wv, p, ln, lds); } }
        if (ph == 0) grid.sync(); else xcd_barrier(wv, bar, bst);
    }
}

extern "C" void kernel_launch(void* const* d_in, const int* in_sizes, int n_in, void* d_out, int out_size, void* d_ws, size_t ws_size, hipStream_t stream) {
    static int grid_blocks = 0;
    if (grid_blocks == 0) {
        if (n_in != N_INPUTS || ws_size < WS_NEED) { fprintf(stderr, "kernel_launch: need %d inputs and %zu bytes of workspace; got %d, %zu\n", N_INPUTS, (size_t)WS_NEED, n_in, ws_size); grid_blocks = -1; return; }
        int dev = 0, cus = 0, per_cu = 0;
        hipGetDevice(&dev);
        hipDeviceGetAttribute(&cus, hipDeviceAttributeMultiprocessorCount, dev);
        if (hipFuncSetAttribute((const void*)fwd_megakernel, hipFuncAttributeMaxDynamicSharedMemorySize, LDS_BYTES) != hipSuccess) { fprintf(stderr, "kernel_launch: hipFuncSetAttribute failed\n"); grid_blocks = -1; return; }
        if (hipOccupancyMaxActiveBlocksPerMultiprocessor(&per_cu, (const void*)fwd_megakernel, NTHREADS, LDS_BYTES) != hipSuccess || per_cu < 1) { fprintf(stderr, "kernel_launch: occupancy query gave %d\n", per_cu); per_cu = 1; }
        (void)hipGetLastError();
        grid_blocks = cus * 1;
    }
    if (grid_blocks < 0) return;
        (void)hipMemsetAsync((unsigned char*)d_ws + S_BAR, 0, 16384, stream);
    Params p{};
    for (int i = 0; i < N_INPUTS; ++i) p.in[i] = (const float*)d_in[i];
    p.out = (float*)d_out; p.ws = (unsigned char*)d_ws;
    void* args[] = {&p};
    hipError_t e = hipLaunchCooperativeKernel((const void*)fwd_megakernel, dim3(grid_blocks), dim3(NTHREADS), args, LDS_BYTES, stream);
    if (e != hipSuccess) fprintf(stderr, "cooperative launch failed: %s (grid %d)\n", hipGetErrorString(e), grid_blocks);
}
```

Before: 9.635 ms.

## Split-K tail tiles, rewrite weight transpose, tune filter, hyena conv and softmax

The two large output GEMMs (out-projection and FFN down) now split their leftover tail tiles into two K-halves. The second half is written to a separate buffer, which the row-norm phase adds back using a per-row-block tail mask built in the prologue. Several other changes come with it: an LDS-free register-based transpose in convT, filter MLP weights staged in LDS with larger blocking, Hyena filter normalisation scales precomputed once in e2, two output tiles per wave in the Hyena MFMA conv, and a rescale-skip plus paired exp in attention softmax. The aim is less tail-wave imbalance and less redundant work, at the cost of extra workspace traffic and more complexity.

```diff
diff --git a/kernel.hip b/kernel.hip
--- a/kernel.hip
+++ b/kernel.hip
@@ -10,6 +10,7 @@
 typedef float f32x16 __attribute__((ext_vector_type(16)));
 typedef unsigned u32x4 __attribute__((ext_vector_type(4)));
 typedef unsigned u32x2 __attribute__((ext_vector_type(2)));
+typedef float f32x2 __attribute__((ext_vector_type(2)));
 
 constexpr int DM = 2048, MP = 4096, MS = 16384, MT = 20480, NLAYER = 2;
 constexpr int LP = 256, LS = 2048, BP = 16, BS = 8, PAST = 512, LKS = 2560;
@@ -29,7 +30,7 @@
                  W_BRC = W_BRB + E_WBR * 2, W_O = W_BRC + E_WBR * 2, W_UP = W_O + E_WO * 2, W_DN = W_UP + E_WUP * 2, W_END = W_DN + E_WDN * 2;
 constexpr size_t S_MOD = W_END, SZ_MOD = (size_t)NLAYER * 16 * 9 * 12288 * 4;
 constexpr size_t S_KTS = S_MOD + SZ_MOD, S_KTP = S_KTS + (size_t)1024 * 4096 * 4, S_PARTS = S_KTP + (size_t)1024 * 512 * 4,
-                 S_PARTP = S_PARTS + (size_t)64 * 2048 * 4, S_ROPE = S_PARTP + (size_t)8 * 2048 * 4, S_BAR = S_ROPE + (size_t)2 * 2048 * 32 * 4, S_COMB = S_BAR + 16384, S_END = S_COMB + (size_t)NLAYER * 3 * 9 * 3 * 2048 * 4;
+                 S_PARTP = S_PARTS + (size_t)64 * 2048 * 4, S_ROPE = S_PARTP + (size_t)8 * 2048 * 4, S_BAR = S_ROPE + (size_t)2 * 2048 * 32 * 4, S_COMB = S_BAR + 16384, S_SCALE = S_COMB + (size_t)NLAYER * 3 * 9 * 3 * 2048 * 4, S_TAIL = S_SCALE + 8192, S_END = S_TAIL + 512;
 constexpr size_t AR = S_END;
 constexpr size_t SZ_H = (size_t)MT * 2048 * 2;
 constexpr size_t A_H = AR, A_UU = AR + SZ_H, A_ACT = A_UU + (size_t)MT * UU_LD * 2, AR_END = A_ACT + (size_t)MT * DFF * 2;
@@ -72,16 +73,27 @@
 constexpr int BM = 256, BK = 64, HALF = 128, HTB = HALF * BK * 2, STAGE_BYTES = 8 * HTB, NXCD = 8, WGM = 8;
 __host__ __device__ __forceinline__ int lds_byte(int r, int c) { const int st = (r >> 4) * 2 + (c >> 5), rr = r & 15, cc = c & 31, ob = rr * 64 + cc * 2; return st * 1024 + (ob ^ (((ob >> 9) & 1) << 5)); }
 __host__ __device__ __forceinline__ void stage_rc(int b, int& R, int& C) { const int st = b / 1024, sb = b % 1024, swz = sb ^ (((sb >> 9) & 1) << 5); R = (st >> 1) * 16 + swz / 64; C = (st & 1) * 32 + (swz % 64) / 2; }
-struct Unit { int pm, pn; };
+struct Unit { int pm, pn, kh; };
 struct Gemm { const bf16_t* A; const bf16_t* Bt; int M, N, K; };
 struct StaticOrder {
-    int nM, nN, nwg, G, c;
-    __device__ void init(int M, int N, int G_, int c_) { nM = M / BM; nN = N / BM; nwg = nM * nN; G = G_; c = c_; }
+    int nM, nN, nwg, G, c, nfull;
+    __device__ void init(int M, int N, int G_, int c_, bool split = false) { nM = M / BM; nN = N / BM; nwg = nM * nN; G = G_; c = c_;
+        nfull = nwg; if (split) { const int rem = nwg % G; if (rem > 0 && 2 * rem <= G) nfull = nwg - rem; } }
+    __device__ void tile_of(int wgid, Unit& u) const {
+        { const int q = nwg / NXCD, r = nwg % NXCD, xcd = wgid % NXCD, off = wgid / NXCD; wgid = (xcd < r ? xcd * (q + 1) : r * (q + 1) + (xcd - r) * q) + off; }
+        const int nig = WGM * nN, gid = wgid / nig, fm = gid * WGM, gsz = (nM - fm) < WGM ? (nM - fm) : WGM;
+        u.pm = fm + ((wgid % nig) % gsz); u.pn = (wgid % nig) / gsz;
+    }
     __device__ bool next(int i, Unit& u) const {
-        const long L = (long)i * G + c; if (L >= nwg) return false;
-        int wgid = (int)L; { const int q = nwg / NXCD, r = nwg % NXCD, xcd = wgid % NXCD, off = wgid / NXCD; wgid = (xcd < r ? xcd * (q + 1) : r * (q + 1) + (xcd - r) * q) + off; }
-        const int nig = WGM * nN, gid = wgid / nig, fm = gid * WGM, gsz = (nM - fm) < WGM ? (nM - fm) : WGM;
-        u.pm = fm + ((wgid % nig) % gsz); u.pn = (wgid % nig) / gsz; return true;
+        const long L = (long)i * G + c;
+        int tile = (int)L, kh = -1; bool ok = L < nwg;
+        if (L >= nfull) { const long h = L - nfull; ok = h < 2 * (long)(nwg - nfull); tile = nfull + (int)(h >> 1); kh = (int)(h & 1); }
+        if (!ok) return false;
+        int pm, pn;
+        { int wgid = tile; const int q = nwg / NXCD, r = nwg % NXCD, xcd = wgid % NXCD, off = wgid / NXCD; wgid = (xcd < r ? xcd * (q + 1) : r * (q + 1) + (xcd - r) * q) + off;
+          const int nig = WGM * nN, gid = wgid / nig, fm = gid * WGM, gsz = (nM - fm) < WGM ? (nM - fm) : WGM;
+          pm = fm + ((wgid % nig) % gsz); pn = (wgid % nig) / gsz; }
+        u.pm = pm; u.pn = pn; u.kh = kh; return true;
     }
 };
 template <class Epi>
@@ -120,7 +132,8 @@
 #pragma unroll
                 for (int n = 0; n < 2; ++n) acc[a][b][m][n] = (f32x4){0.f, 0.f, 0.f, 0.f};
     bf16x8 At[4][2], B0[2][2], B1[2][2];
-    const char* cA = (const char*)g.A + (size_t)cur.pm * tstep; const char* cB = (const char*)g.Bt + (size_t)cur.pn * tstep;
+    const size_t khoff = (size_t)(nt / 2) * kstep;
+    const char* cA = (const char*)g.A + (size_t)cur.pm * tstep + (cur.kh == 1 ? khoff : 0); const char* cB = (const char*)g.Bt + (size_t)cur.pn * tstep + (cur.kh == 1 ? khoff : 0);
     PG8_STAGE(PG8_SB(0, 0), cB, voffA); PG8_STAGE(PG8_SA(0, 0), cA, voffA); PG8_STAGE(PG8_SB(0, 1), cB + hstep, voffA); PG8_STAGE(PG8_SA(0, 1), cA + hstep, voffA);
     if (wr == 1) PG8_BAR;
     PG8_WAIT_V(4); PG8_BAR;
@@ -128,9 +141,10 @@
     PG8_WAIT_V(6); PG8_BAR;
     for (;;) {
         const bool has_next = S.next(ui + 1, nxt);
-        const char* nA = has_next ? (const char*)g.A + (size_t)nxt.pm * tstep : cA; const char* nB = has_next ? (const char*)g.Bt + (size_t)nxt.pn * tstep : cB;
-        for (int t = 0; t < nt; t += 2) {
-            const bool last = (t == nt - 2);
+        const char* nA = has_next ? (const char*)g.A + (size_t)nxt.pm * tstep + (nxt.kh == 1 ? khoff : 0) : cA; const char* nB = has_next ? (const char*)g.Bt + (size_t)nxt.pn * tstep + (nxt.kh == 1 ? khoff : 0) : cB;
+        const int ntu = (cur.kh < 0) ? nt : (nt >> 1);
+        for (int t = 0; t < ntu; t += 2) {
+            const bool last = (t == ntu - 2);
             const char* a1 = cA + (size_t)(t + 1) * kstep;
             const char* a2 = last ? nA : cA + (size_t)(t + 2) * kstep; const char* b2 = last ? nB : cB + (size_t)(t + 2) * kstep;
             const char* a3 = a2 + kstep; const char* b3 = b2 + kstep;
@@ -179,13 +193,14 @@
 }
 
 struct EpiBf16 {
-    bf16_t* O; int ldc;
+    bf16_t* O; int ldc; bf16_t* O2;
     __device__ __forceinline__ void operator()(const f32x4 (&acc)[2][2][4][2], const Unit& u, int wr, int wc, int fr, int fq) const {
         const int row0 = u.pm * BM + wr * 64 + fr, col0 = u.pn * BM + wc * 32 + 4 * fq;
+        bf16_t* Ob = (u.kh == 1) ? O2 : O;
 #pragma unroll
         for (int ai = 0; ai < 2; ++ai)
 #pragma unroll
-            for (int m = 0; m < 4; ++m) { bf16_t* rowp = O + (size_t)(row0 + ai * HALF + m * 16) * ldc + col0;
+            for (int m = 0; m < 4; ++m) { bf16_t* rowp = Ob + (size_t)(row0 + ai * HALF + m * 16) * ldc + col0;
 #pragma unroll
                 for (int bj = 0; bj < 2; ++bj)
 #pragma unroll
@@ -252,31 +267,39 @@
 }
 
 template <class Epi>
-__device__ __forceinline__ void run_gemm(int wv, LAS unsigned char* lds, const bf16_t* A, const bf16_t* Bt, int M, int N, int K, const Epi& E) {
+__device__ __forceinline__ void run_gemm(int wv, LAS unsigned char* lds, const bf16_t* A, const bf16_t* Bt, int M, int N, int K, const Epi& E, bool split = false) {
     pg8::Gemm g; g.A = A; g.Bt = Bt; g.M = M; g.N = N; g.K = K;
-    pg8::StaticOrder S; S.init(M, N, (int)gridDim.x, obid());
+    pg8::StaticOrder S; S.init(M, N, (int)gridDim.x, obid(), split);
     pg8::gemm_phase<Epi>(wv, lds, g, S, E);
     __syncthreads();
 }
 
 __device__ __forceinline__ void convT(int wv, const float* __restrict__ src, int K, int N, bf16_t* __restrict__ dst, int gate_shift, LAS unsigned char* lds) {
-    const int tn = N / 64, tk = K / 64, ntile = tn * tk, tid = otid(wv);
-    LAS bf16_t* T = (LAS bf16_t*)lds;
-    for (int tile = obid(); tile < ntile; tile += gridDim.x) {
-        const int tkk = tile / tn, tnn = tile - tkk * tn, k0 = tkk * 64, n0 = tnn * 64;
-        const int kk = tid >> 4, n4 = (tid & 15) * 4;
-#pragma unroll
-        for (int half = 0; half < 2; ++half) {
-            const int k = kk + half * 32;
-            const f32x4 v = *(const f32x4*)(src + (size_t)(k0 + k) * N + n0 + n4);
-#pragma unroll
-            for (int i = 0; i < 4; ++i) T[(n4 + i) * 72 + k] = f2bf(v[i]);
-        }
-        __syncthreads();
-        const int n = tid >> 3, kc = (tid & 7) * 8;
-        int nd = n0 + n; if (gate_shift == 1 && nd >= NGATE0) nd += 192; if (gate_shift == 2) { const int hd = nd >> 8, wi = nd & 255; nd = (wi < 128) ? hd * 128 + wi : 1024 + hd * 128 + (wi - 128); }
-        *(u32x4*)(dst + (size_t)nd * K + k0 + kc) = *(const LAS u32x4*)(T + n * 72 + kc);
-        __syncthreads();
+    const int tid = otid(wv), lane = tid & 63, kq = lane & 7, ng = lane >> 3;
+    const int tn = N / 32, tk = K / 64, ntile = tn * tk, nwaves = gridDim.x * 8;
+    for (int tile = obid() * 8 + (tid >> 6); tile < ntile; tile += 2 * nwaves) {
+        const int tile2 = tile + nwaves; const bool has2 = tile2 < ntile;
+        const int tkk = tile / tn, tnn = tile - tkk * tn, k0 = tkk * 64 + 8 * kq, n0 = tnn * 32 + 4 * ng;
+        const int tkk2 = has2 ? tile2 / tn : tkk, tnn2 = has2 ? tile2 - tkk2 * tn : tnn, k02 = tkk2 * 64 + 8 * kq, n02 = tnn2 * 32 + 4 * ng;
+        f32x4 v[8], v2[8];
+#pragma unroll
+        for (int i = 0; i < 8; ++i) v[i] = *(const f32x4*)(src + (size_t)(k0 + i) * N + n0);
+#pragma unroll
+        for (int i = 0; i < 8; ++i) v2[i] = *(const f32x4*)(src + (size_t)(k02 + i) * N + n02);
+#pragma unroll
+        for (int j = 0; j < 4; ++j) {
+            int nd = n0 + j; if (gate_shift == 1 && nd >= NGATE0) nd += 192; if (gate_shift == 2) { const int hd = nd >> 8, wi = nd & 255; nd = (wi < 128) ? hd * 128 + wi : 1024 + hd * 128 + (wi - 128); }
+            u32x4 w; w.x = cvt_pk_bf16(v[0][j], v[1][j]); w.y = cvt_pk_bf16(v[2][j], v[3][j]); w.z = cvt_pk_bf16(v[4][j], v[5][j]); w.w = cvt_pk_bf16(v[6][j], v[7][j]);
+            *(u32x4*)(dst + (size_t)nd * K + k0) = w;
+        }
+        if (has2) {
+#pragma unroll
+            for (int j = 0; j < 4; ++j) {
+                int nd = n02 + j; if (gate_shift == 1 && nd >= NGATE0) nd += 192; if (gate_shift == 2) { const int hd = nd >> 8, wi = nd & 255; nd = (wi < 128) ? hd * 128 + wi : 1024 + hd * 128 + (wi - 128); }
+                u32x4 w; w.x = cvt_pk_bf16(v2[0][j], v2[1][j]); w.y = cvt_pk_bf16(v2[2][j], v2[3][j]); w.z = cvt_pk_bf16(v2[4][j], v2[5][j]); w.w = cvt_pk_bf16(v2[6][j], v2[7][j]);
+                *(u32x4*)(dst + (size_t)nd * K + k02) = w;
+            }
+        }
     }
 }
 
@@ -309,14 +332,17 @@
     LAS float* z = (LAS float*)lds;
     LAS float* H1 = z + 32 * 33;
     LAS float* H2 = H1 + 32 * 64;
+    LAS float* W1 = H2 + 32 * 64;
+    LAS float* W2 = W1 + 33 * 64;
+    LAS float* BF = W2 + 64 * 64;
     const int tid = otid(wv);
-    const float* w1 = p.in[I_FW1] + (size_t)l * 33 * 64; const float* b1 = p.in[I_FB1] + l * 64;
-    const float* w2 = p.in[I_FW2] + (size_t)l * 64 * 64; const float* b2 = p.in[I_FB2] + l * 64;
     const float* w3 = p.in[I_FW3] + (size_t)l * 64 * 2048; const float* b3 = p.in[I_FB3] + l * 2048;
-    const float* fq = p.in[I_FFREQ] + l * 128;
     for (int u = obid(); u < 72; u += gridDim.x) {
         const int g = (u < 64) ? 1 : 0; const int tc = g ? u : u - 64; const int L = g ? LS : LP; const int t0 = tc * 32;
         float* kT = (float*)(p.ws + (g ? S_KTS : S_KTP)); float* part = (float*)(p.ws + (g ? S_PARTS : S_PARTP));
+        for (int i = tid; i < 33 * 64; i += NTHREADS) W1[i] = p.in[I_FW1][(size_t)l * 33 * 64 + i];
+        for (int i = tid; i < 64 * 64; i += NTHREADS) W2[i] = p.in[I_FW2][(size_t)l * 64 * 64 + i];
+        if (tid < 64) BF[tid] = p.in[I_FB1][l * 64 + tid]; else if (tid < 128) BF[tid] = p.in[I_FB2][l * 64 + tid - 64]; else if (tid < 256) BF[tid] = p.in[I_FFREQ][l * 128 + tid - 128];
         for (int i = tid; i < 32 * 33; i += NTHREADS) {
             const int t = i / 33, e = i - t * 33; const float tf = (float)(t0 + t);
             float v;
@@ -326,17 +352,17 @@
             z[i] = v;
         }
         __syncthreads();
-        for (int i = tid; i < 32 * 64; i += NTHREADS) {
-            const int t = i >> 6, j = i & 63; float s = b1[j];
-            for (int e = 0; e < 33; ++e) s += z[t * 33 + e] * w1[e * 64 + j];
-            H1[i] = sinf(fq[j] * s);
-        }
-        __syncthreads();
-        for (int i = tid; i < 32 * 64; i += NTHREADS) {
-            const int t = i >> 6, j = i & 63; float s = b2[j];
-            for (int e = 0; e < 64; ++e) s += H1[t * 64 + e] * w2[e * 64 + j];
-            H2[i] = sinf(fq[64 + j] * s);
-        }
+#pragma unroll
+        for (int q = 0; q < 4; ++q) { const int i = tid + q * NTHREADS; const int t = i >> 6, j = i & 63; float s = BF[j];
+#pragma unroll
+            for (int e = 0; e < 33; ++e) s += z[t * 33 + e] * W1[e * 64 + j];
+            H1[i] = sinf(BF[128 + j] * s); }
+        __syncthreads();
+#pragma unroll
+        for (int q = 0; q < 4; ++q) { const int i = tid + q * NTHREADS; const int t = i >> 6, j = i & 63; float s = BF[64 + j];
+#pragma unroll 16
+            for (int e = 0; e < 64; ++e) s += H1[t * 64 + e] * W2[e * 64 + j];
+            H2[i] = sinf(BF[192 + j] * s); }
         __syncthreads();
         const int c = tid * 4;
         const f32x4 bias = *(const f32x4*)(b3 + c);
@@ -344,18 +370,19 @@
 #pragma unroll
         for (int j = 0; j < 4; ++j) { const int d = (c + j) & 1023; const float mn = -3.0701134573253945f, mx = -15.350567286626973f; delta[j] = fabsf(mn + (float)d * ((mx - mn) / 1023.0f)); }
         f32x4 psum = (f32x4){0.f, 0.f, 0.f, 0.f};
-        for (int tb = 0; tb < 4; ++tb) {
-            f32x4 acc[8];
-#pragma unroll
-            for (int i = 0; i < 8; ++i) acc[i] = bias;
+        for (int tb = 0; tb < 2; ++tb) {
+            f32x4 acc[16];
+#pragma unroll
+            for (int i = 0; i < 16; ++i) acc[i] = bias;
+#pragma unroll 8
             for (int k = 0; k < 64; ++k) {
                 const f32x4 w = *(const f32x4*)(w3 + (size_t)k * 2048 + c);
 #pragma unroll
-                for (int i = 0; i < 8; ++i) acc[i] += H2[(tb * 8 + i) * 64 + k] * w;
-            }
-#pragma unroll
-            for (int i = 0; i < 8; ++i) {
-                const int t = t0 + tb * 8 + i; const float tn = (float)t / (float)(L - 1);
+                for (int i = 0; i < 16; ++i) acc[i] += H2[(tb * 16 + i) * 64 + k] * w;
+            }
+#pragma unroll
+            for (int i = 0; i < 16; ++i) {
+                const int t = t0 + tb * 16 + i; const float tn = (float)t / (float)(L - 1);
 #pragma unroll
                 for (int j = 0; j < 4; ++j) {
                     const float v = acc[i][j] * __expf(-tn * delta[j]);
@@ -415,13 +442,16 @@
         for (int i = 0; i < 8; ++i) x[i] = *(const f32x4*)(xs + i * 256 + lane * 4);
         if (mode != 0) {
             const bf16_t* o = (const bf16_t*)(p.ws + (mode == 1 ? A_M32 : A_F32)) + (size_t)row * DM;
-            u32x2 ow[8]; float ss = 0.f;
-#pragma unroll
-            for (int i = 0; i < 8; ++i) { ow[i] = *(const u32x2*)(o + i * 256 + lane * 4); const float a = bf_lo(ow[i].x), b = bf_hi(ow[i].x), c = bf_lo(ow[i].y), d = bf_hi(ow[i].y); ss += a * a + b * b + c * c + d * d; }
+            const unsigned tm = ((const unsigned*)(p.ws + S_TAIL))[row >> 8];
+            f32x4 ovv[8]; float ss = 0.f;
+#pragma unroll
+            for (int i = 0; i < 8; ++i) { const u32x2 w = *(const u32x2*)(o + i * 256 + lane * 4); ovv[i] = (f32x4){bf_lo(w.x), bf_hi(w.x), bf_lo(w.y), bf_hi(w.y)};
+                if ((tm >> i) & 1u) { const u32x2 w2 = *(const u32x2*)(o + (size_t)MT * DM + i * 256 + lane * 4); ovv[i] += (f32x4){bf_lo(w2.x), bf_hi(w2.x), bf_lo(w2.y), bf_hi(w2.y)}; }
+                ss += ovv[i][0] * ovv[i][0] + ovv[i][1] * ovv[i][1] + ovv[i][2] * ovv[i][2] + ovv[i][3] * ovv[i][3]; }
             ss = wave_sum(ss, lane);
             const float rstd = rsqrtf(ss * (1.0f / DM) + 1e-6f);
 #pragma unroll
-            for (int i = 0; i < 8; ++i) { const f32x4 ov = (f32x4){bf_lo(ow[i].x), bf_hi(ow[i].x), bf_lo(ow[i].y), bf_hi(ow[i].y)}; x[i] += *(const f32x4*)(cb + i * 256) * (ov * rstd); }
+            for (int i = 0; i < 8; ++i) x[i] += *(const f32x4*)(cb + i * 256) * (ovv[i] * rstd);
         }
 #pragma unroll
         for (int i = 0; i < 8; ++i) *(f32x4*)(X + (size_t)row * DM + i * 256 + lane * 4) = x[i];
@@ -454,6 +484,16 @@
 __device__ __forceinline__ void e2_phase(int wv, const Params& p, int l, LAS unsigned char* lds) {
     const bf16_t* PA = (const bf16_t*)(p.ws + A_PROJA);
     const int tid = otid(wv), lane = tid & 63;
+    {
+        const int gidx = obid() * NTHREADS + tid;
+        if (gidx < 2048) {
+            const int g = gidx >> 10, d = gidx & 1023; const int NU = g ? 64 : 8;
+            const float* part = (const float*)(p.ws + (g ? S_PARTS : S_PARTP));
+            float tot = 0.f;
+            for (int i = 0; i < NU; ++i) tot += part[i * 2048 + d] + part[i * 2048 + 1024 + d];
+            ((float*)(p.ws + S_SCALE))[gidx] = 1.0f / tot;
+        }
+    }
     {
         bf16_t* CQN = (bf16_t*)(p.ws + A_CQN); bf16_t* KC = (bf16_t*)(p.ws + A_KEYSC); bf16_t* KP = (bf16_t*)(p.ws + A_KPER);
         float* out_ckv = p.out + (size_t)MT * DM; float* out_kpe = out_ckv + (size_t)BP * NLAYER * LP * 256;
@@ -580,49 +620,54 @@
     const int tid = otid(wv), wid = tid >> 6, lane = tid & 63, r = lane & 31, hh = lane >> 5;
     const bf16_t* ZZT = (const bf16_t*)(p.ws + A_ZZT); bf16_t* YCT = (bf16_t*)(p.ws + A_YCT);
     const float* hbias = p.in[I_HBIAS] + l * 1024;
+    LAS bf16_t* cp = (LAS bf16_t*)lds;
+    LAS bf16_t* zz = (LAS bf16_t*)(lds + 65536);
+    LAS float* kf = (LAS float*)(lds + 98304);
     for (int u = obid(); u < 2048; u += gridDim.x) {
         const int g = (u < 1024) ? 1 : 0, d = u & 1023;
         const int L = g ? LS : LP, B = g ? BS : BP, L2 = 2 * L, NB = L / 32, NI = 32 / B, NT = NB / NI, lgB = g ? 3 : 4;
         const float* kT = (const float*)(p.ws + (g ? S_KTS : S_KTP)) + (size_t)d * L2;
-        const float* part = (const float*)(p.ws + (g ? S_PARTS : S_PARTP));
-        const int NU = g ? 64 : 8;
-        float tot = 0.f;
-        for (int i = 0; i < NU; ++i) tot += part[i * 2048 + d] + part[i * 2048 + 1024 + d];
-        const float scale = 1.0f / tot; const float bias = hbias[d];
-        LAS bf16_t* cp = (LAS bf16_t*)lds;
-        LAS bf16_t* zz = (LAS bf16_t*)(lds + 65536);
-        for (int idx = tid; idx < 8 * L2; idx += NTHREADS) {
-            const int c = idx / L2, m = idx - c * L2; const int rpos = (m + c) & (L2 - 1); const int n = (L2 - rpos) & (L2 - 1);
-            float v = kT[n] * scale; if (n == 0) v += bias;
-            cp[idx] = f2bf(v);
-        }
+        const float scale = ((const float*)(p.ws + S_SCALE))[g * 1024 + d]; const float bias = hbias[d];
+        for (int i = tid; i < L2 / 4; i += NTHREADS) { f32x4 v = *(const f32x4*)(kT + i * 4); v *= scale; if (i == 0) v[0] += bias; *(LAS f32x4*)(kf + i * 4) = v; }
         const size_t zbase = g ? (size_t)BP * 1024 * LP : 0;
         for (int ch = tid; ch < B * L / 8; ch += NTHREADS) {
             const int b = ch / (L / 8), s8 = ch - b * (L / 8);
             *(LAS u32x4*)(zz + b * L + s8 * 8) = *(const u32x4*)(ZZT + zbase + ((size_t)b * 1024 + d) * L + s8 * 8);
         }
         __syncthreads();
+        for (int ck = tid; ck < L2; ck += NTHREADS) {
+            const int c = ck / (L2 / 8), m0 = (ck - c * (L2 / 8)) * 8;
+            float f[8];
+#pragma unroll
+            for (int j = 0; j < 8; ++j) f[j] = kf[(L2 - (m0 + c + j)) & (L2 - 1)];
+            *(LAS u32x4*)(cp + c * L2 + m0) = pack8(f);
+        }
+        __syncthreads();
         const int Iloc = r >> lgB, b = r & (B - 1);
-        for (int nt = wid; nt < NT; nt += 8) {
+        for (int nt = wid * 2; nt < NT; nt += 16) {
             const int I0 = nt * NI;
-            f32x16 acc;
-#pragma unroll
-            for (int i = 0; i < 16; ++i) acc[i] = 0.f;
-            for (int dl = I0 - (NB - 1); dl <= I0 + NI - 1; ++dl) {
-                const int J = I0 + Iloc - dl; const bool valid = (J >= 0) && (J < NB);
+            f32x16 acc0, acc1;
+#pragma unroll
+            for (int i = 0; i < 16; ++i) { acc0[i] = 0.f; acc1[i] = 0.f; }
+            for (int dl = I0 - (NB - 1); dl <= I0 + 2 * NI - 1; ++dl) {
+                const int J0 = I0 + Iloc - dl, J1 = J0 + NI; const bool v0 = (J0 >= 0) && (J0 < NB), v1 = (J1 >= 0) && (J1 < NB);
 #pragma unroll
                 for (int ks = 0; ks < 2; ++ks) {
                     const int i0 = (16 * ks + 8 * hh - 32 * dl - r) & (L2 - 1); const int c = i0 & 7, q = i0 >> 3;
                     const bf16x8 Af = *(const LAS bf16x8*)(cp + c * L2 + q * 8);
-                    bf16x8 Bf = (bf16x8){0, 0, 0, 0, 0, 0, 0, 0};
-                    if (valid) Bf = *(const LAS bf16x8*)(zz + b * L + 32 * J + 16 * ks + 8 * hh);
-                    acc = __builtin_amdgcn_mfma_f32_32x32x16_bf16(Af, Bf, acc, 0, 0, 0);
+                    bf16x8 B0 = (bf16x8){0, 0, 0, 0, 0, 0, 0, 0}, B1 = B0;
+                    if (v0) B0 = *(const LAS bf16x8*)(zz + b * L + 32 * J0 + 16 * ks + 8 * hh);
+                    if (v1) B1 = *(const LAS bf16x8*)(zz + b * L + 32 * J1 + 16 * ks + 8 * hh);
+                    acc0 = __builtin_amdgcn_mfma_f32_32x32x16_bf16(Af, B0, acc0, 0, 0, 0);
+                    acc1 = __builtin_amdgcn_mfma_f32_32x32x16_bf16(Af, B1, acc1, 0, 0, 0);
                 }
             }
-            const int I = I0 + Iloc;
-            bf16_t* op = YCT + zbase + ((size_t)b * 1024 + d) * L + 32 * I + 4 * hh;
-#pragma unroll
-            for (int g4 = 0; g4 < 4; ++g4) { u32x2 w; w.x = cvt_pk_bf16(acc[4 * g4], acc[4 * g4 + 1]); w.y = cvt_pk_bf16(acc[4 * g4 + 2], acc[4 * g4 + 3]); *(u32x2*)(op + 8 * g4) = w; }
+            bf16_t* op = YCT + zbase + ((size_t)b * 1024 + d) * L + 32 * (I0 + Iloc) + 4 * hh;
+#pragma unroll
+            for (int g4 = 0; g4 < 4; ++g4) {
+                u32x2 w; w.x = cvt_pk_bf16(acc0[4 * g4], acc0[4 * g4 + 1]); w.y = cvt_pk_bf16(acc0[4 * g4 + 2], acc0[4 * g4 + 3]); *(u32x2*)(op + 8 * g4) = w;
+                u32x2 w1; w1.x = cvt_pk_bf16(acc1[4 * g4], acc1[4 * g4 + 1]); w1.y = cvt_pk_bf16(acc1[4 * g4 + 2], acc1[4 * g4 + 3]); *(u32x2*)(op + 32 * NI + 8 * g4) = w1;
+            }
         }
         __syncthreads();
     }
@@ -728,25 +773,32 @@
                     sacc[kk] = __builtin_amdgcn_mfma_f32_32x32x16_bf16(kf, qf[s], sacc[kk], 0, 0, 0);
                 }
             }
-            float mx = sacc[0][0];
-#pragma unroll
-            for (int kk = 0; kk < 2; ++kk)
-#pragma unroll
-                for (int i = 0; i < 16; ++i) mx = fmaxf(mx, sacc[kk][i]);
+            float mx0 = fmaxf(sacc[0][0], sacc[1][0]), mx1 = fmaxf(sacc[0][1], sacc[1][1]);
+#pragma unroll
+            for (int i = 2; i < 16; i += 2) { mx0 = __builtin_fmaxf(__builtin_fmaxf(mx0, sacc[0][i]), sacc[1][i]); mx1 = __builtin_fmaxf(__builtin_fmaxf(mx1, sacc[0][i + 1]), sacc[1][i + 1]); }
+            float mx = fmaxf(mx0, mx1);
             mx = fmaxf(mx, shx(mx, 32, lane));
             const float mnew = fmaxf(mrun, mx);
+            const bool resc = __builtin_amdgcn_ballot_w64(mnew != mrun) != 0ull;
             const float alpha = __builtin_amdgcn_exp2f((mrun - mnew) * sc2);
             mrun = mnew;
-            float ps = 0.f;
+            const float nm = -mnew * sc2;
+            f32x2 ps2 = (f32x2){0.f, 0.f};
 #pragma unroll
             for (int kk = 0; kk < 2; ++kk)
 #pragma unroll
-                for (int i = 0; i < 16; ++i) { const float pv = __builtin_amdgcn_exp2f((sacc[kk][i] - mnew) * sc2); sacc[kk][i] = pv; ps += pv; }
-            lrun = lrun * alpha + ps;
-#pragma unroll
-            for (int ct = 0; ct < 4; ++ct)
-#pragma unroll
-                for (int i = 0; i < 16; ++i) oacc[ct][i] *= alpha;
+                for (int i = 0; i < 16; i += 2) {
+                    f32x2 a = (f32x2){sacc[kk][i], sacc[kk][i + 1]}; a = a * sc2 + nm;
+                    a.x = __builtin_amdgcn_exp2f(a.x); a.y = __builtin_amdgcn_exp2f(a.y);
+                    sacc[kk][i] = a.x; sacc[kk][i + 1] = a.y; ps2 += a;
+                }
+            lrun = lrun * alpha + (ps2.x + ps2.y);
+            if (resc) {
+#pragma unroll
+                for (int ct = 0; ct < 4; ++ct)
+#pragma unroll
+                    for (int i = 0; i < 16; ++i) oacc[ct][i] *= alpha;
+            }
 #pragma unroll
             for (int ks = 0; ks < 4; ++ks) {
                 const int kk = ks >> 1, s2 = ks & 1;
@@ -957,7 +1009,7 @@
 #pragma unroll 1
             for (int rp = 0; rp < nrep; ++rp) {
                 if (kind == K_I3 && rp >= REP_GEMM) { A = (const bf16_t*)(ws + A_KEYSC); Bt = (const bf16_t*)(ws + W_UKV); O = (bf16_t*)(ws + A_KN); N = 1024; K = 256; Mr = KROWS; }
-                run_gemm(wv, lds, A, Bt, Mr, N, K, pg8::EpiBf16{O, N});
+                run_gemm(wv, lds, A, Bt, Mr, N, K, pg8::EpiBf16{O, N, O});
             }
         }
         if (kind == K_I3) {
@@ -985,7 +1037,7 @@
             const bool g6 = (kind == K_G6);
 #pragma unroll 1
             for (int rp = 0; rp < REP_GEMM; ++rp)
-            run_gemm(wv, lds, (const bf16_t*)(ws + (g6 ? A_MBF : A_ACT)), (const bf16_t*)(ws + (g6 ? W_O : W_DN)), MT, DM, g6 ? DM : DFF, pg8::EpiBf16{(bf16_t*)(ws + (g6 ? A_M32 : A_F32)), DM});
+            run_gemm(wv, lds, (const bf16_t*)(ws + (g6 ? A_MBF : A_ACT)), (const bf16_t*)(ws + (g6 ? W_O : W_DN)), MT, DM, g6 ? DM : DFF, pg8::EpiBf16{(bf16_t*)(ws + (g6 ? A_M32 : A_F32)), DM, (bf16_t*)(ws + (g6 ? A_M32 : A_F32)) + (size_t)MT * DM}, true);
         }
         if (kind == K_E2) {
 #pragma unroll 1
@@ -995,7 +1047,13 @@
             for (int rp = 0; rp < REP_ELT; ++rp) e9_phase(wv, p, l); }
         if (kind == K_ROW0 || kind == K_ROW1 || kind == K_ROW2) row_phase(wv, p, l, kind == K_ROW0 ? 0 : (kind == K_ROW1 ? 1 : 2));
         if (kind == K_COMB) comb_phase(wv, p);
-        if (kind == K_PRO) { ada_phase(wv, p, lds); rope_table_phase(wv, p); }
+        if (kind == K_PRO) {
+            if (obid() == 0) {
+                pg8::StaticOrder S; S.init(MT, DM, (int)gridDim.x, 0, true);
+                const int t0 = otid(wv);
+                if (t0 < S.nwg - S.nfull) { pg8::Unit uu; S.tile_of(S.nfull + t0, uu); atomicOr((unsigned*)(p.ws + S_TAIL) + uu.pm, 1u << uu.pn); }
+            }
+            ada_phase(wv, p, lds); rope_table_phase(wv, p); }
         if (kind == K_PRO || (kind == K_ROW2 && l + 1 < NLAYER)) { const int ln = (kind == K_PRO) ? 0 : l + 1;
 #pragma unroll 1
             for (int rp = 0; rp < REP_CVT; ++rp) { filter_phase(wv, p, ln, lds); convert_layer(wv, p, ln, lds); } }
@@ -1017,6 +1075,7 @@
     }
     if (grid_blocks < 0) return;
         (void)hipMemsetAsync((unsigned char*)d_ws + S_BAR, 0, 16384, stream);
+    (void)hipMemsetAsync((unsigned char*)d_ws + S_TAIL, 0, 512, stream);
     Params p{};
     for (int i = 0; i < N_INPUTS; ++i) p.in[i] = (const float*)d_in[i];
     p.out = (float*)d_out; p.ws = (unsigned char*)d_ws;
```

After: 9.170 ms. -4.8%, faster.
